# Optimization experiments

Hardware: AMD Instinct MI355X
Metric: run time of the kernel (lower is better)

Reference implementation:

```python
"""One inference step of a hybrid diffusion / flow-matching backbone (2 trunk layers).

Layer 0 (even): adaLN-modulated input -> single combined input projection whose columns are
partitioned between a Hyena order-2 gated bidirectional long convolution (512 channels) and
multi-head latent attention (4 heads, low-rank KV, decoupled 2-D axial rotary key); outputs
concatenated -> one output projection -> DeepNorm post-LayerNorm; then squared-ReLU MLP.
Layer 1 (odd): grouped FNet mixing (real part of the 2-D DFT over (positions, 128-channel group))
-> linear map -> DeepNorm post-LayerNorm; then squared-ReLU MLP.

Inputs:
  x_prompt       (BATCH, SEQ, D_MODEL)            context tokens of new requests (group i)
  x_sample       (DEC_BATCH, DEC_SEQ, D_MODEL)    noisy latent tokens (group ii), grid width GRID_W
  cache_l0_ckv   (DEC_BATCH, PAST_LEN, KV_LORA)   cached RMS-normalised compressed context KV (layer 0)
  cache_l0_krope (DEC_BATCH, PAST_LEN, QK_ROPE)   cached context decoupled rotary key (no position)
  c              (DEC_BATCH, D_MODEL)             conditioning vectors of the latent requests
  c_ctx          (D_MODEL,)                       learned context modulation vector
  followed by the weights.
Outputs (tuple):
  y_prompt (BATCH, SEQ, D_MODEL), y_sample (DEC_BATCH, DEC_SEQ, D_MODEL),
  ctx_ckv (BATCH, SEQ, KV_LORA), ctx_krope (BATCH, SEQ, QK_ROPE)
"""
import math
import jax, jax.numpy as jnp
from jax import lax

D_MODEL = 1024
BATCH = 16
SEQ = 256
DEPTH = 2
DEC_BATCH = 2
DEC_SEQ = 4096
PAST_LEN = 256

GRID_W = 64
HY_CH = D_MODEL // 2
FILT_BANDS = 16
FILT_EMB = 1 + 2 * FILT_BANDS
FILT_ORDER = 64
FAST_DECAY_PCT = 0.3
SLOW_DECAY_PCT = 1.5
DECAY_TARGET = 1e-2
MAX_DECAY = math.log(DECAY_TARGET) / FAST_DECAY_PCT
MIN_DECAY = math.log(DECAY_TARGET) / SLOW_DECAY_PCT
SHORT_CONV = 3
MLA_HEADS = 4
QK_NOPE = 128
QK_ROPE = 64
V_HEAD = 128
Q_LORA = D_MODEL // 4
KV_LORA = D_MODEL // 8
ROPE_THETA = 10000.0
Q_BLOCK = 128
FN_GROUPS = 8
FN_GROUP_CH = D_MODEL // FN_GROUPS
D_FF = 4 * D_MODEL
ALPHA = (2 * DEPTH) ** 0.25
BETA = (8 * DEPTH) ** -0.25
LN_EPS = 1e-5
RMS_EPS = 1e-6
W_IN0 = 3 * HY_CH + Q_LORA + KV_LORA + QK_ROPE
MIX_OUT0 = HY_CH + MLA_HEADS * V_HEAD


def layer_norm_plain(x):
    xf = x.astype(jnp.float32)
    mu = jnp.mean(xf, axis=-1, keepdims=True)
    var = jnp.mean(jnp.square(xf - mu), axis=-1, keepdims=True)
    return (xf - mu) * lax.rsqrt(var + LN_EPS)


def layer_norm(x, g, b):
    y = layer_norm_plain(x) * g.astype(jnp.float32) + b.astype(jnp.float32)
    return y.astype(x.dtype)


def rms_norm(x, g):
    xf = x.astype(jnp.float32)
    y = xf * lax.rsqrt(jnp.mean(jnp.square(xf), axis=-1, keepdims=True) + RMS_EPS)
    return (y * g.astype(jnp.float32)).astype(x.dtype)


def modulation(cond, w, b):
    m = jax.nn.silu(cond) @ w + b
    return jnp.split(m[:, None, :], 6, axis=-1)


def adaln(x, shift, scale):
    return (layer_norm_plain(x) * (1.0 + scale.astype(jnp.float32)) + shift.astype(jnp.float32)).astype(x.dtype)


def post_residual(x, out, gate, g, b):
    return layer_norm(ALPHA * x + gate * out, g, b)


def short_conv3(x, w, b):
    xp = jnp.pad(x, ((0, 0), (1, 1), (0, 0)))
    return xp[:, :-2] * w[0] + xp[:, 1:-1] * w[1] + xp[:, 2:] * w[2] + b


def hyena_filters(L, w1, b1, freq, w2, b2, w3):
    f32 = jnp.float32
    t = jnp.linspace(0.0, 1.0, L, dtype=f32)[:, None]
    w_ang = 2.0 * math.pi * jnp.arange(L, dtype=f32) / L
    bands = jnp.linspace(1e-4, FILT_BANDS - 1, FILT_BANDS, dtype=f32)
    ang = w_ang[:, None] * bands[None, :]
    z = jnp.concatenate([t, jnp.cos(ang), -jnp.sin(ang)], axis=-1)
    fr = freq.astype(f32)
    h = jnp.sin(fr * (z @ w1.astype(f32) + b1.astype(f32)))
    h = jnp.sin(fr * (h @ w2.astype(f32) + b2.astype(f32)))
    h = h @ w3.astype(f32)
    deltas = jnp.abs(jnp.linspace(MIN_DECAY, MAX_DECAY, HY_CH, dtype=f32))
    decay = jnp.exp(-t * deltas[None, :])
    h = h.reshape(L, 2, HY_CH) * decay[:, None, :]
    h = h / jnp.sum(jnp.abs(h), axis=(0, 1), keepdims=True)
    return h[:, 0], h[:, 1]


def long_conv_bidir(u, h_fwd, h_bwd, skip):
    L = u.shape[1]
    uf = u.astype(jnp.float32)
    k = jnp.concatenate([h_fwd, jnp.zeros((1, HY_CH), jnp.float32), h_bwd[1:][::-1]], axis=0)
    U = jnp.fft.rfft(uf, n=2 * L, axis=1)
    K = jnp.fft.rfft(k, n=2 * L, axis=0)
    y = jnp.fft.irfft(U * K[None], n=2 * L, axis=1)[:, :L]
    return y + uf * skip.astype(jnp.float32)


def hyena_mixer(p, conv_w, conv_b, hf_w1, hf_b1, hf_freq, hf_w2, hf_b2, hf_w3, hf_skip):
    L = p.shape[1]
    p = short_conv3(p, conv_w, conv_b)
    x0, x1, v = jnp.split(p, 3, axis=-1)
    h_fwd, h_bwd = hyena_filters(L, hf_w1, hf_b1, hf_freq, hf_w2, hf_b2, hf_w3)
    v = long_conv_bidir(v * x1, h_fwd, h_bwd, hf_skip).astype(p.dtype)
    return v * x0


def grid_rope_tables(L):
    rows = L // GRID_W
    f32 = jnp.float32
    row = jnp.repeat(jnp.arange(rows, dtype=f32), GRID_W)
    col = jnp.tile(jnp.arange(GRID_W, dtype=f32), rows)
    half = QK_ROPE // 2
    inv = 1.0 / (ROPE_THETA ** (jnp.arange(0, half, 2, dtype=f32) / half))
    ar = row[:, None] * inv[None, :]
    ac = col[:, None] * inv[None, :]
    ang = jnp.stack([ar, ar, ac, ac], axis=1).reshape(L, QK_ROPE)
    return jnp.cos(ang), jnp.sin(ang)


def apply_rope(x, cos, sin):
    xs = x.reshape(x.shape[:-1] + (2, 2, QK_ROPE // 4))
    x1, x2 = xs[..., 0, :], xs[..., 1, :]
    rot = jnp.stack([-x2, x1], axis=-2).reshape(x.shape)
    return (x * cos + rot * sin).astype(x.dtype)


def block_attention(q, k, v):
    b, lq, h, dk = q.shape
    nb = lq // Q_BLOCK
    scale = 1.0 / math.sqrt(dk)
    qb = q.reshape(b, nb, Q_BLOCK, h, dk).transpose(1, 0, 2, 3, 4)

    def attend(q_blk):
        s = jnp.einsum('bqhd,bkhd->bhqk', q_blk, k).astype(jnp.float32) * scale
        p = jax.nn.softmax(s, axis=-1)
        return jnp.einsum('bhqk,bkhd->bqhd', p.astype(v.dtype), v)

    ob = lax.map(attend, qb)
    return ob.transpose(1, 0, 2, 3, 4).reshape(b, lq, h, v.shape[-1])


def mla_query(q_c, q_norm, q_up):
    b, l, _ = q_c.shape
    q = (rms_norm(q_c, q_norm) @ q_up).reshape(b, l, MLA_HEADS, QK_NOPE + QK_ROPE)
    return q[..., :QK_NOPE], q[..., QK_NOPE:]


def mla_attend(q_nope, q_pe, kv_n, k_pe, kv_up):
    b, lk, _ = kv_n.shape
    kv = (kv_n @ kv_up).reshape(b, lk, MLA_HEADS, QK_NOPE + V_HEAD)
    k_nope, v = kv[..., :QK_NOPE], kv[..., QK_NOPE:]
    k_rope = jnp.broadcast_to(k_pe[:, :, None, :], (b, lk, MLA_HEADS, QK_ROPE)).astype(k_nope.dtype)
    k = jnp.concatenate([k_nope, k_rope], axis=-1)
    q = jnp.concatenate([q_nope, q_pe.astype(q_nope.dtype)], axis=-1)
    o = block_attention(q, k, v)
    return o.reshape(o.shape[0], o.shape[1], MLA_HEADS * V_HEAD)


def ab_front(x, mods, w_in, hyena_p):
    h = adaln(x, mods[0], mods[1])
    z = h @ w_in
    hy, q_c, kv_c, k_pe = jnp.split(z, [3 * HY_CH, 3 * HY_CH + Q_LORA, 3 * HY_CH + Q_LORA + KV_LORA], axis=-1)
    y_hy = hyena_mixer(hy, *hyena_p)
    return y_hy, q_c, kv_c, k_pe


def layer_ab_context(x, mods, w_in, hyena_p, mla_p, w_out, g, b):
    q_norm, q_up, kv_norm, kv_up = mla_p
    y_hy, q_c, kv_c, k_pe = ab_front(x, mods, w_in, hyena_p)
    q_nope, q_pe = mla_query(q_c, q_norm, q_up)
    kv_n = rms_norm(kv_c, kv_norm)
    y_mla = mla_attend(q_nope, q_pe, kv_n, k_pe, kv_up)
    out = jnp.concatenate([y_hy, y_mla.astype(y_hy.dtype)], axis=-1) @ w_out
    return post_residual(x, out, mods[2], g, b), kv_n, k_pe


def layer_ab_latent(x, mods, ctx_ckv, ctx_krope, w_in, hyena_p, mla_p, w_out, g, b):
    q_norm, q_up, kv_norm, kv_up = mla_p
    L = x.shape[1]
    y_hy, q_c, kv_c, k_pe = ab_front(x, mods, w_in, hyena_p)
    cos, sin = grid_rope_tables(L)
    q_nope, q_pe = mla_query(q_c, q_norm, q_up)
    q_pe = apply_rope(q_pe, cos[None, :, None, :], sin[None, :, None, :])
    k_pe = apply_rope(k_pe, cos[None], sin[None])
    kv_n = rms_norm(kv_c, kv_norm)
    kv_all = jnp.concatenate([kv_n, ctx_ckv.astype(kv_n.dtype)], axis=1)
    kpe_all = jnp.concatenate([k_pe, ctx_krope.astype(k_pe.dtype)], axis=1)
    y_mla = mla_attend(q_nope, q_pe, kv_all, kpe_all, kv_up)
    out = jnp.concatenate([y_hy, y_mla.astype(y_hy.dtype)], axis=-1) @ w_out
    return post_residual(x, out, mods[2], g, b)


def fourier_mix(h):
    b, l, d = h.shape
    hg = h.astype(jnp.float32).reshape(b, l, FN_GROUPS, FN_GROUP_CH)
    y = jnp.fft.fft2(hg, axes=(1, 3), norm='ortho').real
    return y.reshape(b, l, d).astype(h.dtype)


def layer_c(x, mods, w_out, g, b):
    h = adaln(x, mods[0], mods[1])
    out = fourier_mix(h) @ w_out
    return post_residual(x, out, mods[2], g, b)


def channel_mixer(x, mods, w1, w2, g, b):
    h = adaln(x, mods[3], mods[4])
    out = jnp.square(jax.nn.relu(h @ w1)) @ w2
    return post_residual(x, out, mods[5], g, b)


def setup_inputs(seed: int = 0) -> dict:
    key = jax.random.key(seed)
    ks = iter(jax.random.split(key, 48))
    f32 = jnp.float32

    def nrm(shape, scale):
        return jax.random.normal(next(ks), shape, f32) * scale

    def gain(n):
        return 1.0 + nrm((n,), 0.02)

    d = D_MODEL
    inp = {}
    inp['x_prompt'] = nrm((BATCH, SEQ, d), 1.0)
    inp['x_sample'] = nrm((DEC_BATCH, DEC_SEQ, d), 1.0)
    inp['cache_l0_ckv'] = nrm((DEC_BATCH, PAST_LEN, KV_LORA), 1.0)
    inp['cache_l0_krope'] = nrm((DEC_BATCH, PAST_LEN, QK_ROPE), 1.0)
    inp['c'] = nrm((DEC_BATCH, d), 1.0)
    inp['c_ctx'] = nrm((d,), 1.0)
    inp['l0_ada_w'] = nrm((d, 6 * d), d ** -0.5)
    inp['l0_ada_b'] = nrm((6 * d,), 0.02)
    inp['l0_w_in'] = nrm((d, W_IN0), d ** -0.5)
    inp['l0_conv_w'] = nrm((SHORT_CONV, 3 * HY_CH), SHORT_CONV ** -0.5)
    inp['l0_conv_b'] = nrm((3 * HY_CH,), 0.02)
    inp['l0_hf_w1'] = nrm((FILT_EMB, FILT_ORDER), FILT_EMB ** -0.5)
    inp['l0_hf_b1'] = nrm((FILT_ORDER,), 0.1)
    inp['l0_hf_freq'] = 1.0 + nrm((FILT_ORDER,), 0.1)
    inp['l0_hf_w2'] = nrm((FILT_ORDER, FILT_ORDER), FILT_ORDER ** -0.5)
    inp['l0_hf_b2'] = nrm((FILT_ORDER,), 0.1)
    inp['l0_hf_w3'] = nrm((FILT_ORDER, 2 * HY_CH), FILT_ORDER ** -0.5)
    inp['l0_hf_skip'] = nrm((HY_CH,), 0.5)
    inp['l0_q_norm'] = gain(Q_LORA)
    inp['l0_q_up'] = nrm((Q_LORA, MLA_HEADS * (QK_NOPE + QK_ROPE)), Q_LORA ** -0.5)
    inp['l0_kv_norm'] = gain(KV_LORA)
    inp['l0_kv_up'] = nrm((KV_LORA, MLA_HEADS * (QK_NOPE + V_HEAD)), KV_LORA ** -0.5)
    inp['l0_w_out'] = nrm((MIX_OUT0, d), BETA * MIX_OUT0 ** -0.5)
    inp['l0_ln1_g'] = gain(d)
    inp['l0_ln1_b'] = nrm((d,), 0.02)
    inp['l0_mlp_w1'] = nrm((d, D_FF), d ** -0.5)
    inp['l0_mlp_w2'] = nrm((D_FF, d), BETA * D_FF ** -0.5)
    inp['l0_ln2_g'] = gain(d)
    inp['l0_ln2_b'] = nrm((d,), 0.02)
    inp['l1_ada_w'] = nrm((d, 6 * d), d ** -0.5)
    inp['l1_ada_b'] = nrm((6 * d,), 0.02)
    inp['l1_w_out'] = nrm((d, d), BETA * d ** -0.5)
    inp['l1_ln1_g'] = gain(d)
    inp['l1_ln1_b'] = nrm((d,), 0.02)
    inp['l1_mlp_w1'] = nrm((d, D_FF), d ** -0.5)
    inp['l1_mlp_w2'] = nrm((D_FF, d), BETA * D_FF ** -0.5)
    inp['l1_ln2_g'] = gain(d)
    inp['l1_ln2_b'] = nrm((d,), 0.02)
    return inp


def reference(x_prompt, x_sample, cache_l0_ckv, cache_l0_krope, c, c_ctx,
              l0_ada_w, l0_ada_b, l0_w_in, l0_conv_w, l0_conv_b,
              l0_hf_w1, l0_hf_b1, l0_hf_freq, l0_hf_w2, l0_hf_b2, l0_hf_w3, l0_hf_skip,
              l0_q_norm, l0_q_up, l0_kv_norm, l0_kv_up, l0_w_out,
              l0_ln1_g, l0_ln1_b, l0_mlp_w1, l0_mlp_w2, l0_ln2_g, l0_ln2_b,
              l1_ada_w, l1_ada_b, l1_w_out, l1_ln1_g, l1_ln1_b,
              l1_mlp_w1, l1_mlp_w2, l1_ln2_g, l1_ln2_b):
    hyena_p = (l0_conv_w, l0_conv_b, l0_hf_w1, l0_hf_b1, l0_hf_freq, l0_hf_w2, l0_hf_b2, l0_hf_w3, l0_hf_skip)
    mla_p = (l0_q_norm, l0_q_up, l0_kv_norm, l0_kv_up)
    ada_w = (l0_ada_w, l1_ada_w)
    ada_b = (l0_ada_b, l1_ada_b)
    ln1 = ((l0_ln1_g, l0_ln1_b), (l1_ln1_g, l1_ln1_b))
    mlp = ((l0_mlp_w1, l0_mlp_w2), (l1_mlp_w1, l1_mlp_w2))
    ln2 = ((l0_ln2_g, l0_ln2_b), (l1_ln2_g, l1_ln2_b))

    xc, xs = x_prompt, x_sample
    ctx_ckv = None
    ctx_krope = None
    for l in range(DEPTH):
        mc = modulation(c_ctx[None, :], ada_w[l], ada_b[l])
        ms = modulation(c, ada_w[l], ada_b[l])
        g1, b1 = ln1[l]
        if l % 2 == 0:
            xc, ctx_ckv, ctx_krope = layer_ab_context(xc, mc, l0_w_in, hyena_p, mla_p, l0_w_out, g1, b1)
            xs = layer_ab_latent(xs, ms, cache_l0_ckv, cache_l0_krope, l0_w_in, hyena_p, mla_p, l0_w_out, g1, b1)
        else:
            xc = layer_c(xc, mc, l1_w_out, g1, b1)
            xs = layer_c(xs, ms, l1_w_out, g1, b1)
        w1, w2 = mlp[l]
        g2, b2 = ln2[l]
        xc = channel_mixer(xc, mc, w1, w2, g2, b2)
        xs = channel_mixer(xs, ms, w1, w2, g2, b2)
    return (xc, xs, ctx_ckv, ctx_krope)
```

## Files before the change

### kernel.hip

```cpp
#include <hip/hip_runtime.h>
#include <hip/hip_bf16.h>
#include <cstdio>
#include <cstdint>
#include <cmath>
namespace pg8 {
#define PG8_LAS __attribute__((address_space(3)))
typedef unsigned short bf16_t;
typedef short bf16x8 __attribute__((ext_vector_type(8)));
typedef float f32x4 __attribute__((ext_vector_type(4)));
typedef unsigned u32x4 __attribute__((ext_vector_type(4)));
constexpr int BM = 256, BK = 64, HALF = 128, HTB = HALF * BK * 2  , STAGE_BYTES = 8 * HTB, NXCD = 8, WGM = 8;

__host__ __device__ __forceinline__ int lds_byte(int r, int c) { const int st = (r >> 4) * 2 + (c >> 5), rr = r & 15, cc = c & 31, ob = rr * 64 + cc * 2; return st * 1024 + (ob ^ (((ob >> 9) & 1) << 5)); }
__host__ __device__ __forceinline__ void stage_rc(int b, int& R, int& C) { const int st = b / 1024, sb = b % 1024, swz = sb ^ (((sb >> 9) & 1) << 5); R = (st >> 1) * 16 + swz / 64; C = (st & 1) * 32 + (swz % 64) / 2; }
__host__ __device__ __forceinline__ int perm32(int rho) { const int n = rho >> 4, i = rho & 15; return 8 * (i >> 2) + 4 * n + (i & 3); }

struct Unit { int pm, pn; };
struct Gemm { const bf16_t* A; const bf16_t* Bt; int M, N, K; };

struct StaticOrder {
    int nM, nN, nwg, G, c;
    __host__ __device__ void init(int M, int N, int G_, int c_) { nM = M / BM; nN = N / BM; nwg = nM * nN; G = G_; c = c_; }
    __host__ __device__ bool next(int i, Unit& u) const {
        const long L = (long)i * G + c; if (L >= nwg) return false;
        int wgid = (int)L; { const int q = nwg / NXCD, r = nwg % NXCD, xcd = wgid % NXCD, off = wgid / NXCD; wgid = (xcd < r ? xcd * (q + 1) : r * (q + 1) + (xcd - r) * q) + off; }
        const int nig = WGM * nN, gid = wgid / nig, fm = gid * WGM, gsz = (nM - fm) < WGM ? (nM - fm) : WGM;
        u.pm = fm + ((wgid % nig) % gsz); u.pn = (wgid % nig) / gsz; return true;
    }
    __device__ __forceinline__ void a_ready(const Unit&) const {}
    __device__ __forceinline__ void done(const Unit&) const {}
};

__device__ __forceinline__ unsigned cvt_pk_bf16(float lo, float hi) { unsigned r; asm volatile("v_cvt_pk_bf16_f32 %0, %1, %2" : "=v"(r) : "v"(lo), "v"(hi)); return r; }
template <class Epi, class Sched, bool ALIGN_EPI = false, bool SP2 = false>
__device__ __forceinline__ void gemm_phase(PG8_LAS unsigned char* lds, const Gemm g, const Sched& S, const Epi& E, const int tid) {
    const int wid = __builtin_amdgcn_readfirstlane(tid >> 6), lane = tid & 63, wr = wid >> 2, wc = wid & 3, fr = lane & 15, fq = lane >> 4;
    const int K = g.K, nt = K / BK;
    unsigned voffA[2], voffB[2];
#pragma unroll
    for (int i = 0; i < 2; ++i) { int R, C; stage_rc(tid * 16 + i * 8192, R, C); const int Rb = Epi::PERM ? ((R & ~31) + perm32(R & 31)) : R;
        voffA[i] = (unsigned)(R * K + C) * 2u; voffB[i] = (unsigned)(Rb * K + C) * 2u; }
    const size_t kstep = (size_t)(BK * 2);
    const size_t hstep = (size_t)HALF * K * 2;
    const size_t tstep = 2 * hstep;
    const unsigned ldsw = (unsigned)wid * 1024u;
    const int aoff = lds_byte(wr * 64 + fr, fq * 8), boff = lds_byte(wc * 32 + fr, fq * 8);
#define PG8_SA(b, h) (((b) * 2 + (h)) * HTB)
#define PG8_SB(b, h) ((4 + (b) * 2 + (h)) * HTB)
#define PG8_STAGE(bufoff, gbase, voff) do { _Pragma("unroll") for (int _i = 0; _i < 2; ++_i) \
        __builtin_amdgcn_global_load_lds((const unsigned*)((const char*)(gbase) + (voff)[_i]), (PG8_LAS unsigned*)(lds + (bufoff) + ldsw + _i * 8192), 16, 0, 0); } while (0)
#define PG8_LDA(dst, b, h) do { _Pragma("unroll") for (int m = 0; m < 4; ++m) _Pragma("unroll") for (int k = 0; k < 2; ++k) dst[m][k] = *(const PG8_LAS bf16x8*)(lds + PG8_SA(b, h) + aoff + m * 2048 + k * 1024); } while (0)
#define PG8_LDB(dst, b, h) do { _Pragma("unroll") for (int n = 0; n < 2; ++n) _Pragma("unroll") for (int k = 0; k < 2; ++k) dst[n][k] = *(const PG8_LAS bf16x8*)(lds + PG8_SB(b, h) + boff + n * 2048 + k * 1024); } while (0)
#define PG8_MMA(ai, bj, At, Bt) do { __builtin_amdgcn_s_setprio(1); _Pragma("unroll") for (int m = 0; m < 4; ++m) _Pragma("unroll") for (int n = 0; n < 2; ++n) _Pragma("unroll") for (int k = 0; k < 2; ++k) \
        acc[ai][bj][m][n] = __builtin_amdgcn_mfma_f32_16x16x32_bf16(Bt[n][k], At[m][k], acc[ai][bj][m][n], 0, 0, 0); __builtin_amdgcn_s_setprio(0); } while (0)
#define PG8_WAIT_V(n) asm volatile("s_waitcnt vmcnt(" #n ")" ::: "memory")
#define PG8_WAIT_L(n) asm volatile("s_waitcnt lgkmcnt(" #n ")" ::: "memory")
#define PG8_BAR __builtin_amdgcn_s_barrier()
#define PG8_SCHED __builtin_amdgcn_sched_barrier(0)
    Unit cur, nxt; int ui = 0;
    if (!S.next(0, cur)) return;
    f32x4 acc[2][2][4][2];
#pragma unroll
    for (int a = 0; a < 2; ++a)
#pragma unroll
        for (int b = 0; b < 2; ++b)
#pragma unroll
            for (int m = 0; m < 4; ++m)
#pragma unroll
                for (int n = 0; n < 2; ++n) acc[a][b][m][n] = (f32x4){0.f, 0.f, 0.f, 0.f};
    bf16x8 At[4][2], B0[2][2], B1[2][2];
    const char* cA = (const char*)g.A + (size_t)cur.pm * tstep; const char* cB = (const char*)g.Bt + (size_t)cur.pn * tstep;
    S.a_ready(cur);
    if constexpr (SP2) {
        PG8_STAGE(PG8_SB(0, 0), cB, voffB); PG8_STAGE(PG8_SB(0, 1), cB + hstep, voffB); PG8_STAGE(PG8_SA(0, 0), cA, voffA); PG8_STAGE(PG8_SA(0, 1), cA + hstep, voffA);
        if (wr == 1) PG8_BAR;
        PG8_WAIT_V(2); PG8_BAR;
        PG8_STAGE(PG8_SB(1, 0), cB + kstep, voffB); PG8_STAGE(PG8_SA(1, 0), cA + kstep, voffA); PG8_STAGE(PG8_SB(1, 1), cB + hstep + kstep, voffB);
        PG8_WAIT_V(6); PG8_BAR;
    } else {
        PG8_STAGE(PG8_SB(0, 0), cB, voffB); PG8_STAGE(PG8_SA(0, 0), cA, voffA); PG8_STAGE(PG8_SB(0, 1), cB + hstep, voffB); PG8_STAGE(PG8_SA(0, 1), cA + hstep, voffA);
        if (wr == 1) PG8_BAR;
        PG8_WAIT_V(4); PG8_BAR;
        PG8_STAGE(PG8_SB(1, 0), cB + kstep, voffB); PG8_STAGE(PG8_SA(1, 0), cA + kstep, voffA); PG8_STAGE(PG8_SB(1, 1), cB + hstep + kstep, voffB);
        PG8_WAIT_V(6); PG8_BAR;
    }
    for (;;) {
        const bool has_next = S.next(ui + 1, nxt);
        const char* nA = has_next ? (const char*)g.A + (size_t)nxt.pm * tstep : cA; const char* nB = has_next ? (const char*)g.Bt + (size_t)nxt.pn * tstep : cB;
        for (int t = 0; t < nt; t += 2) {
            const bool last = (t == nt - 2);
            const char* a1 = cA + (size_t)(t + 1) * kstep;
            const char* a2 = last ? nA : cA + (size_t)(t + 2) * kstep; const char* b2 = last ? nB : cB + (size_t)(t + 2) * kstep;
            const char* a3 = a2 + kstep; const char* b3 = b2 + kstep;
            if (last && has_next) S.a_ready(nxt);
            if constexpr (SP2) {
            PG8_LDB(B0, 0, 0); PG8_LDB(B1, 0, 1); PG8_SCHED; PG8_LDA(At, 0, 0); PG8_STAGE(PG8_SA(1, 1), a1 + hstep, voffA);
            PG8_WAIT_V(8); PG8_WAIT_L(0); PG8_BAR; PG8_MMA(0, 0, At, B0); PG8_MMA(0, 1, At, B1); PG8_BAR; PG8_SCHED;
            PG8_LDA(At, 0, 1); PG8_STAGE(PG8_SB(0, 0), b2, voffB); PG8_STAGE(PG8_SB(0, 1), b2 + hstep, voffB); PG8_STAGE(PG8_SA(0, 0), a2, voffA);
            PG8_WAIT_V(8); PG8_WAIT_L(0); PG8_BAR; PG8_MMA(1, 0, At, B0); PG8_MMA(1, 1, At, B1); PG8_BAR; PG8_SCHED;
            PG8_LDB(B0, 1, 0); PG8_LDB(B1, 1, 1); PG8_SCHED; PG8_LDA(At, 1, 0); PG8_STAGE(PG8_SA(0, 1), a2 + hstep, voffA);
            PG8_WAIT_V(8); PG8_WAIT_L(0); PG8_BAR; PG8_MMA(0, 0, At, B0); PG8_MMA(0, 1, At, B1); PG8_BAR; PG8_SCHED;
            PG8_LDA(At, 1, 1); PG8_STAGE(PG8_SB(1, 0), b3, voffB); PG8_STAGE(PG8_SB(1, 1), b3 + hstep, voffB); PG8_STAGE(PG8_SA(1, 0), a3, voffA);
            PG8_WAIT_V(8); PG8_WAIT_L(0); PG8_BAR; PG8_MMA(1, 0, At, B0); PG8_MMA(1, 1, At, B1); PG8_BAR; PG8_SCHED;
            } else {
            PG8_LDB(B0, 0, 0); PG8_SCHED; PG8_LDA(At, 0, 0); PG8_STAGE(PG8_SA(1, 1), a1 + hstep, voffA);
            PG8_WAIT_L(8); PG8_BAR; PG8_WAIT_L(0); PG8_MMA(0, 0, At, B0); PG8_BAR; PG8_SCHED;
            PG8_LDB(B1, 0, 1); PG8_STAGE(PG8_SB(0, 0), b2, voffB);
            PG8_BAR; PG8_WAIT_L(0); PG8_MMA(0, 1, At, B1); PG8_BAR;
            PG8_LDA(At, 0, 1); PG8_STAGE(PG8_SA(0, 0), a2, voffA);
            PG8_BAR; PG8_WAIT_L(0); PG8_MMA(1, 0, At, B0); PG8_BAR; PG8_SCHED;
            PG8_STAGE(PG8_SB(0, 1), b2 + hstep, voffB);
            PG8_WAIT_V(6); PG8_BAR; PG8_MMA(1, 1, At, B1); PG8_BAR;
            PG8_LDB(B0, 1, 0); PG8_SCHED; PG8_LDA(At, 1, 0); PG8_STAGE(PG8_SA(0, 1), a2 + hstep, voffA);
            PG8_WAIT_L(8); PG8_BAR; PG8_WAIT_L(0); PG8_MMA(0, 0, At, B0); PG8_BAR; PG8_SCHED;
            PG8_LDB(B1, 1, 1); PG8_STAGE(PG8_SB(1, 0), b3, voffB);
            PG8_BAR; PG8_WAIT_L(0); PG8_MMA(0, 1, At, B1); PG8_BAR;
            PG8_LDA(At, 1, 1); PG8_STAGE(PG8_SA(1, 0), a3, voffA);
            PG8_BAR; PG8_WAIT_L(0); PG8_MMA(1, 0, At, B0); PG8_BAR; PG8_SCHED;
            PG8_STAGE(PG8_SB(1, 1), b3 + hstep, voffB);
            PG8_WAIT_V(6); PG8_BAR; PG8_MMA(1, 1, At, B1); PG8_BAR;
            }
        }
        if constexpr (ALIGN_EPI) { if (wr == 0) PG8_BAR; }
        if constexpr (!Epi::AFTER_DRAIN) { E(acc, cur, wr, wc, fr, fq); S.done(cur); }
        if (!has_next) break;
#pragma unroll
        for (int a = 0; a < 2; ++a)
#pragma unroll
            for (int b = 0; b < 2; ++b)
#pragma unroll
                for (int m = 0; m < 4; ++m)
#pragma unroll
                    for (int n = 0; n < 2; ++n) acc[a][b][m][n] = (f32x4){0.f, 0.f, 0.f, 0.f};
        cur = nxt; cA = nA; cB = nB; ++ui;
        if constexpr (ALIGN_EPI) { if (wr == 1) PG8_BAR; }
    }
    PG8_WAIT_V(0);
    if constexpr (!ALIGN_EPI) { if (wr == 0) PG8_BAR; }
    PG8_BAR;
    if constexpr (Epi::AFTER_DRAIN) { E.fused(acc, cur, wr, wc, fr, fq, lds, wid, lane); S.done(cur); }
#undef PG8_SA
#undef PG8_SB
#undef PG8_STAGE
#undef PG8_LDA
#undef PG8_LDB
#undef PG8_MMA
#undef PG8_WAIT_V
#undef PG8_WAIT_L
#undef PG8_BAR
#undef PG8_SCHED
}
}
#ifndef PG8_SP2
#define PG8_SP2 true
#endif
#ifndef PG8_ALIGN
#define PG8_ALIGN true
#endif
#ifndef MK_PER_PHASE
#define MK_PER_PHASE 0
#endif

constexpr int DM = 1024, FF = 4096;
constexpr int LP = 256, BP = 16, LS = 4096, BS = 2, PAST = 256;
constexpr int NP = BP * LP;
constexpr int NSR = BS * LS;
constexpr int MT = NP + NSR;
constexpr int MKV = MT + BS * PAST;
constexpr int LKS = LS + PAST;
constexpr int HY = 512, NH = 4, DQK = 192, DNOPE = 128, DROPE = 64, DVH = 128, QL = 256, KVL = 128;
constexpr int WINP = 2048;
constexpr float LN_EPS = 1e-5f, RMS_EPS = 1e-6f, ALPHA = 1.41421356237309515f;
constexpr int NPHASE = 17;

constexpr int att_shm_bytes = 2 * 16384 + 2 * 24576 + 2048 + 8 * 8 * 1024;
constexpr size_t MiB = 1u << 20, KiB = 1024;
constexpr size_t WS_CTL = 0, CTL_ZERO_BYTES = 1 * MiB;
constexpr size_t WS_MODS = 1 * MiB;
constexpr size_t WS_D256 = 1 * MiB + 256 * KiB;
constexpr size_t WS_H2 = 1 * MiB + 512 * KiB;
constexpr size_t WS_FPART_S = 3 * MiB;
constexpr size_t WS_FPART_P = 3 * MiB + 256 * KiB;
constexpr size_t WS_WIN_T = 4 * MiB, WS_QUP_T = 8 * MiB, WS_KVUP_T = 8 * MiB + 512 * KiB, WS_WOUT0_T = 9 * MiB;
constexpr size_t WS_W1_0 = 11 * MiB, WS_W2_0 = 19 * MiB, WS_W1_1 = 27 * MiB, WS_W2_1 = 35 * MiB, WS_WFOLD_T = 43 * MiB;
constexpr size_t WS_T = 48 * MiB;
constexpr size_t WS_FT_S = 48 * MiB, WS_FT_P = 64 * MiB, WS_UT_S = 65 * MiB, WS_UT_P = 73 * MiB;
constexpr size_t WS_W1T = 80 * MiB, WS_CBD = 82 * MiB;
constexpr size_t WS_D4096 = 96 * MiB;
constexpr size_t WS_KF_S = 96 * MiB, WS_KF_P = 109 * MiB, WS_V_S = 115 * MiB, WS_V_P = 124 * MiB;
constexpr size_t WS_H = 128 * MiB;
constexpr size_t WS_P = 152 * MiB, WS_ZS = 188 * MiB, WS_QN = 212 * MiB, WS_KVN = 218 * MiB, WS_Q = 225 * MiB, WS_X0 = 243 * MiB;
constexpr size_t WS_HID = 152 * MiB, WS_UV = 152 * MiB;
constexpr size_t WS_END = 256 * MiB;
constexpr int CW_TMO = 0, CW_Q = 64, CW_BAR = 4096, CW_ATT = 16384;
constexpr size_t WS_APART = 152 * MiB; constexpr int APART_F = 8 * 4 * 16 * 64 + 8 * 128;

constexpr int RING_BYTES = 131072, LDSCTL_OFF = 160 * 1024 - 512, MISC_OFF = LDSCTL_OFF + 320, LDS_BYTES = 160 * 1024;
static_assert(att_shm_bytes <= LDSCTL_OFF, "attention scratch fits below the LDS control words");

#define GAS __attribute__((address_space(1)))
#define LAS __attribute__((address_space(3)))
typedef unsigned short bf16;
typedef unsigned v4u __attribute__((ext_vector_type(4)));
typedef unsigned v2u __attribute__((ext_vector_type(2)));
typedef float f32x4 __attribute__((ext_vector_type(4)));
typedef GAS unsigned gu32;
#define RLX_AGENT __ATOMIC_RELAXED, __HIP_MEMORY_SCOPE_AGENT
#define LDS_WAIT() asm volatile("s_waitcnt lgkmcnt(0)" ::: "memory")
__device__ __forceinline__ unsigned f2bf(float f) { unsigned u = __builtin_bit_cast(unsigned, f); return (u + 0x7fffu + ((u >> 16) & 1u)) >> 16; }
__device__ __forceinline__ unsigned pk2(float lo, float hi) { return f2bf(lo) | (f2bf(hi) << 16); }
__device__ __forceinline__ float bf2f(unsigned short b) { return __builtin_bit_cast(float, (unsigned)b << 16); }
__device__ __forceinline__ float wave_sum(float v) {
#pragma unroll
    for (int o = 1; o < 64; o <<= 1) v += __shfl_xor(v, o);
    return v;
}
__device__ __forceinline__ float fsin_rev(float rev) { return __builtin_amdgcn_sinf(__builtin_amdgcn_fractf(rev)); }
__device__ __forceinline__ float fcos_rev(float rev) { return __builtin_amdgcn_cosf(__builtin_amdgcn_fractf(rev)); }
constexpr float INV_2PI = 0.15915494309189535f;
__device__ __forceinline__ float fexp(float x) { return __builtin_amdgcn_exp2f(x * 1.4426950408889634f); }

__device__ __forceinline__ int fresh_lane() { int l; asm volatile("v_mbcnt_lo_u32_b32 %0, -1, 0\n\tv_mbcnt_hi_u32_b32 %0, -1, %0" : "=v"(l)); return l; }
#define XB_TMO      128
#define XB_XCNT(j)  (256  + 64 * (j))
#define XB_XSUB(j)  (1280 + 64 * (j))
#define XB_XGEN(j)  (2304 + 64 * (j))
#define XB_TOP      3328
#define XB_TOPGEN   3392
#define XCD_BAR_WORDS 3456
#define XB_SPIN_CAP (1u << 23)
__device__ __forceinline__ unsigned xb_ld(unsigned* p)              { return __hip_atomic_load(p, __ATOMIC_RELAXED, __HIP_MEMORY_SCOPE_AGENT); }
__device__ __forceinline__ unsigned xb_add(unsigned* p, unsigned v) { return __hip_atomic_fetch_add(p, v, __ATOMIC_RELAXED, __HIP_MEMORY_SCOPE_AGENT); }
__device__ __forceinline__ unsigned xb_xcc_id() { return (unsigned)__builtin_amdgcn_s_getreg((3 << 11) | 20) & 0xFu; }
#define XB_SPIN(cond, bar) do { unsigned _sp = 0; while (cond) { __builtin_amdgcn_s_sleep(1); \
    if ((++_sp & 255u) == 0u) { if (xb_ld(&(bar)[XB_TMO])) break; if (_sp > XB_SPIN_CAP) { atomicAdd(&(bar)[XB_TMO], 1u); break; } } } } while (0)
struct XcdBarrier { unsigned* bar; unsigned x; volatile LAS unsigned* st; };
__device__ __forceinline__ XcdBarrier xcd_barrier_post(unsigned* bar, volatile LAS unsigned* st) {
    XcdBarrier b; b.bar = bar; b.x = xb_xcc_id(); b.st = st;
    if (threadIdx.x == 0) (void)xb_add(&bar[XB_XCNT(b.x)], 1u);
    return b;
}
__device__ __forceinline__ void xcd_barrier_complete(unsigned* bar, unsigned x, unsigned& nloc, unsigned& nx) {
    const unsigned G = gridDim.x * gridDim.y * gridDim.z;
    unsigned sum, cnt, mine, sp = 0u;
    for (;;) {
        sum = 0u; cnt = 0u; mine = 0u;
#pragma unroll
        for (unsigned j = 0; j < 16; ++j) { const unsigned c = xb_ld(&bar[XB_XCNT(j)]); sum += c; cnt += (c > 0u) ? 1u : 0u; mine = (j == x) ? c : mine; }
        if (sum == G) break;
        __builtin_amdgcn_s_sleep(1);
        if ((++sp & 255u) == 0u) { if (xb_ld(&bar[XB_TMO])) break; if (sp > XB_SPIN_CAP) { atomicAdd(&bar[XB_TMO], 1u); break; } }
    }
    nloc = mine > 0u ? mine : 1u; nx = cnt > 0u ? cnt : 1u;
}
__device__ __forceinline__ void xcd_barrier(const XcdBarrier& b) {
    asm volatile("s_waitcnt vmcnt(0)" ::: "memory");
    __syncthreads();
    if (threadIdx.x == 0) {
        unsigned* bar = b.bar;
        __builtin_amdgcn_s_waitcnt(0);
        unsigned nloc = b.st[0], nx = b.st[1];
        if (nloc == 0u) { xcd_barrier_complete(bar, b.x, nloc, nx); b.st[0] = nloc; b.st[1] = nx; }
        const unsigned old = xb_add(&bar[XB_XSUB(b.x)], 1u);
        const unsigned gen = old / nloc;
        if (old + 1u == (gen + 1u) * nloc) {
            __builtin_amdgcn_fence(__ATOMIC_RELEASE, "agent");
            asm volatile("s_waitcnt vmcnt(0)" ::: "memory");
            const unsigned og = xb_add(&bar[XB_TOP], 1u);
            const unsigned tg = og / nx;
            if (og + 1u == (tg + 1u) * nx) xb_add(&bar[XB_TOPGEN], 1u);
            else XB_SPIN(xb_ld(&bar[XB_TOPGEN]) == tg, bar);
            __builtin_amdgcn_fence(__ATOMIC_ACQUIRE, "agent");
            xb_add(&bar[XB_XGEN(b.x)], 1u);
            asm volatile("s_waitcnt vmcnt(0)" ::: "memory");
        } else {
            XB_SPIN(xb_ld(&bar[XB_XGEN(b.x)]) == gen, bar);
            __builtin_amdgcn_fence(__ATOMIC_ACQUIRE, "agent");
            asm volatile("s_waitcnt vmcnt(0)" ::: "memory");
        }
    }
    __syncthreads();
}

struct Args { const float* in[38]; float* out; unsigned char* ws; int ph_lo, ph_hi, li, pad; };
enum { I_XP = 0, I_XS, I_CKV, I_CKR, I_C, I_CCTX, I_ADA0_W, I_ADA0_B, I_WIN, I_CONVW, I_CONVB, I_HFW1, I_HFB1, I_HFFREQ, I_HFW2, I_HFB2, I_HFW3, I_HFSKIP,
       I_QNORM, I_QUP, I_KVNORM, I_KVUP, I_WOUT0, I_LN1G0, I_LN1B0, I_W1_0, I_W2_0, I_LN2G0, I_LN2B0, I_ADA1_W, I_ADA1_B, I_WOUT1, I_LN1G1, I_LN1B1, I_W1_1, I_W2_1, I_LN2G1, I_LN2B1 };
constexpr size_t OUT_CKV = (size_t)MT * DM, OUT_CKR = OUT_CKV + (size_t)NP * KVL;

__device__ __forceinline__ int req_of_row(int m) { return m < NP ? 0 : 1 + (m - NP) / LS; }

using pg8::f32x4; using pg8::Unit; using pg8::BM; using pg8::HALF; using pg8::cvt_pk_bf16;
typedef unsigned u32x4 __attribute__((ext_vector_type(4)));
__device__ __forceinline__ u32x4 pack8(const f32x4& a, const f32x4& b) { u32x4 w; w.x = cvt_pk_bf16(a[0], a[1]); w.y = cvt_pk_bf16(a[2], a[3]); w.z = cvt_pk_bf16(b[0], b[1]); w.w = cvt_pk_bf16(b[2], b[3]); return w; }

struct EpiWin {
    static constexpr bool PERM = true, AFTER_DRAIN = false;
    bf16* P; float* ZS;
    __device__ __forceinline__ void operator()(const f32x4 (&acc)[2][2][4][2], const Unit& u, int wr, int wc, int fr, int fq) const {
        const int row0 = u.pm * BM + wr * 64 + fr, colt = u.pn * BM + wc * 32 + 8 * fq;
#pragma unroll
        for (int ai = 0; ai < 2; ++ai)
#pragma unroll
            for (int m = 0; m < 4; ++m) { const int row = row0 + ai * HALF + m * 16;
#pragma unroll
                for (int bj = 0; bj < 2; ++bj) { const int col = colt + bj * HALF;
                    if (u.pn < 6) *(u32x4*)(P + (size_t)row * 1536 + col) = pack8(acc[ai][bj][m][0], acc[ai][bj][m][1]);
                    else { float* d = ZS + (size_t)row * 512 + (col - 1536); *(f32x4*)d = acc[ai][bj][m][0]; *(f32x4*)(d + 4) = acc[ai][bj][m][1]; } } }
    }
};
struct EpiStore {
    static constexpr bool PERM = true, AFTER_DRAIN = false;
    bf16* O; int ld;
    __device__ __forceinline__ void operator()(const f32x4 (&acc)[2][2][4][2], const Unit& u, int wr, int wc, int fr, int fq) const {
        const int row0 = u.pm * BM + wr * 64 + fr, colt = u.pn * BM + wc * 32 + 8 * fq;
#pragma unroll
        for (int ai = 0; ai < 2; ++ai)
#pragma unroll
            for (int m = 0; m < 4; ++m) { const int row = row0 + ai * HALF + m * 16;
#pragma unroll
                for (int bj = 0; bj < 2; ++bj) *(u32x4*)(O + (size_t)row * ld + colt + bj * HALF) = pack8(acc[ai][bj][m][0], acc[ai][bj][m][1]); }
    }
};
struct EpiKV {
    static constexpr bool PERM = true, AFTER_DRAIN = false;
    bf16 *KFs, *KFp, *Vs, *Vp;
    __device__ __forceinline__ void operator()(const f32x4 (&acc)[2][2][4][2], const Unit& u, int wr, int wc, int fr, int fq) const {
        const int m0 = u.pm * BM; bf16* kf; bf16* vv; int lk, key0, b;
        if (m0 < NP) { b = m0 / LP; key0 = 0; lk = LP; kf = KFp; vv = Vp; }
        else if (m0 < MT) { b = (m0 - NP) / LS; key0 = (m0 - NP) % LS; lk = LKS; kf = KFs; vv = Vs; }
        else { b = (m0 - MT) / PAST; key0 = LS + (m0 - MT) % PAST; lk = LKS; kf = KFs; vv = Vs; }
        const int h = u.pn;
        int rloc = wr * 64 + fr, c8 = wc * 32 + 8 * fq; asm volatile("" : "+v"(rloc), "+v"(c8));
#pragma unroll
        for (int ai = 0; ai < 2; ++ai)
#pragma unroll
            for (int m = 0; m < 4; ++m) { const int key = key0 + rloc + ai * HALF + m * 16; const size_t kr = (size_t)(b * NH + h) * lk + key;
                *(u32x4*)(kf + kr * DQK + c8) = pack8(acc[ai][0][m][0], acc[ai][0][m][1]);
                *(u32x4*)(vv + kr * DVH + c8) = pack8(acc[ai][1][m][0], acc[ai][1][m][1]); }
    }
};
struct EpiRes {
    static constexpr bool PERM = false, AFTER_DRAIN = false;
    const float* xp; const float* xs; const float* gate;
    float* T;
    __device__ __forceinline__ void operator()(const f32x4 (&acc)[2][2][4][2], const Unit& u, int wr, int wc, int fr, int fq) const {
        const int m0 = u.pm * BM, row0 = m0 + wr * 64 + fr, col0 = u.pn * BM + wc * 32 + 4 * fq;
        const float* g = gate + (size_t)req_of_row(m0) * 6144;
        f32x4 gv[2][2];
#pragma unroll
        for (int bj = 0; bj < 2; ++bj)
#pragma unroll
            for (int n = 0; n < 2; ++n) gv[bj][n] = *(const f32x4*)(g + col0 + bj * HALF + n * 16);
#pragma unroll
        for (int ai = 0; ai < 2; ++ai)
#pragma unroll
            for (int m = 0; m < 4; ++m) { const int row = row0 + ai * HALF + m * 16;
                const float* xr = (row < NP) ? xp + (size_t)row * DM : xs + (size_t)(row - NP) * DM;
#pragma unroll
                for (int bj = 0; bj < 2; ++bj)
#pragma unroll
                    for (int n = 0; n < 2; ++n) { const int col = col0 + bj * HALF + n * 16; const f32x4 xv = *(const f32x4*)(xr + col);
                        *(f32x4*)(T + (size_t)row * DM + col) = xv * ALPHA + gv[bj][n] * acc[ai][bj][m][n]; } }
    }
};
struct EpiUp {
    static constexpr bool PERM = true, AFTER_DRAIN = false;
    bf16* H;
    __device__ __forceinline__ void operator()(const f32x4 (&acc)[2][2][4][2], const Unit& u, int wr, int wc, int fr, int fq) const {
        const int row0 = u.pm * BM + wr * 64 + fr, colt = u.pn * BM + wc * 32 + 8 * fq;
#pragma unroll
        for (int ai = 0; ai < 2; ++ai)
#pragma unroll
            for (int m = 0; m < 4; ++m) { const int row = row0 + ai * HALF + m * 16;
#pragma unroll
                for (int bj = 0; bj < 2; ++bj) { f32x4 a = acc[ai][bj][m][0], b = acc[ai][bj][m][1];
#pragma unroll
                    for (int e = 0; e < 4; ++e) { const float x = fmaxf(a[e], 0.f), y = fmaxf(b[e], 0.f); a[e] = x * x; b[e] = y * y; }
                    *(u32x4*)(H + (size_t)row * FF + colt + bj * HALF) = pack8(a, b); } }
    }
};
struct EpiDft {
    static constexpr bool PERM = true, AFTER_DRAIN = false;
    bf16* UV; int L, tokbase;
    __device__ __forceinline__ void operator()(const f32x4 (&acc)[2][2][4][2], const Unit& u, int wr, int wc, int fr, int fq) const {
        const int rho0 = u.pm * BM + wr * 64 + fr, n0 = u.pn * BM + wc * 32 + 8 * fq, hl = L >> 1;
#pragma unroll
        for (int ai = 0; ai < 2; ++ai)
#pragma unroll
            for (int m = 0; m < 4; ++m) { const int rho = rho0 + ai * HALF + m * 16; const int part = rho > hl ? 1 : 0; const int k = part ? rho - hl : rho;
#pragma unroll
                for (int bj = 0; bj < 2; ++bj) { const int n = n0 + bj * HALF, b = n >> 10, c = n & 1023;
                    const f32x4 a0 = acc[ai][bj][m][0], a1 = acc[ai][bj][m][1];
                    bf16* r1 = UV + (size_t)(tokbase + b * L + k) * 2048 + part * 1024 + c;
                    *(u32x4*)r1 = pack8(a0, a1);
                    if (k != 0 && k != hl) { bf16* r2 = UV + (size_t)(tokbase + b * L + (L - k)) * 2048 + part * 1024 + c;
                        *(u32x4*)r2 = part ? pack8(-a0, -a1) : pack8(a0, a1); }
                    else if (part == 0) *(u32x4*)(r1 + 1024) = (u32x4){0u, 0u, 0u, 0u}; } }
    }
};

namespace att {
using bf16x8 = __attribute__((ext_vector_type(8))) short;
using s16x4  = __attribute__((ext_vector_type(4))) short;
using f32x16 = __attribute__((ext_vector_type(16))) float;
constexpr int DK = 192, DV = 128, NW = 8, QBLK = 32, KVBLK = 64;
constexpr float SCALE = 0.07216878364870322f;
constexpr float THR = 8.f;
constexpr int SHM_V = KVBLK * DV * 2, SHM_K = KVBLK * DK * 2, SHM_QR = 2 * SHM_V + 2 * SHM_K + NW * 64 * 4, NQR = 4  , SHM_ATTN = SHM_QR + NW * (12 - NQR) * 1024;
#define KSWZ(row, colB) ((row) * 384 + ((colB) ^ (((row) & 7) << 4)))
#define SBAR() __builtin_amdgcn_sched_barrier(0)
__device__ __forceinline__ int crow(int r, int hi) { return (r & 3) + 8 * (r >> 2) + 4 * hi; }
__device__ __forceinline__ unsigned cvtpk(float lo, float hi) { unsigned r; asm volatile("v_cvt_pk_bf16_f32 %0, %1, %2" : "=v"(r) : "v"(lo), "v"(hi)); return r; }
__device__ __forceinline__ void partialSM(f32x16& p0, f32x16& p1, float& m_reg, float& mn, float& alpha) {
  constexpr float C = SCALE * 1.4426950408889634f;
  float pmax = p0[0];
#pragma unroll
  for (int r = 1; r < 16; ++r) pmax = fmaxf(pmax, p0[r]);
#pragma unroll
  for (int r = 0; r < 16; ++r) pmax = fmaxf(pmax, p1[r]);
  { auto rr = __builtin_amdgcn_permlane32_swap(__float_as_uint(pmax), __float_as_uint(pmax), false, false);
    pmax = fmaxf(__uint_as_float(rr[0]), __uint_as_float(rr[1])); }
  if (__builtin_expect(__all(pmax - m_reg <= THR / SCALE), 1)) { mn = m_reg; alpha = 1.f; }
  else { mn = fmaxf(m_reg, pmax); alpha = __builtin_amdgcn_exp2f((m_reg - mn) * C); m_reg = mn; }
  float mnC = -mn * C;
#pragma unroll
  for (int r = 0; r < 16; ++r) p0[r] = fmaf(p0[r], C, mnC);
#pragma unroll
  for (int r = 0; r < 16; ++r) p1[r] = fmaf(p1[r], C, mnC);
#pragma unroll
  for (int r = 0; r < 16; ++r) p0[r] = __builtin_amdgcn_exp2f(p0[r]);
}
__device__ __forceinline__ void finishSM(f32x16& p0, f32x16& p1, float alpha, float& l_reg, bf16x8& pa0, bf16x8& pa1, bf16x8& pa2, bf16x8& pa3) {
#pragma unroll
  for (int r = 0; r < 16; ++r) p1[r] = __builtin_amdgcn_exp2f(p1[r]);
  float ps = 0;
#pragma unroll
  for (int r = 0; r < 16; ++r) ps += p0[r];
#pragma unroll
  for (int r = 0; r < 16; ++r) ps += p1[r];
  { auto rr = __builtin_amdgcn_permlane32_swap(__float_as_uint(ps), __float_as_uint(ps), false, false);
    ps = __uint_as_float(rr[0]) + __uint_as_float(rr[1]); }
  l_reg = l_reg * alpha + ps;
#define PK4(P, BASE, OUT) do { unsigned a0 = cvtpk(P[BASE + 0], P[BASE + 1]), a1 = cvtpk(P[BASE + 2], P[BASE + 3]);   \
    unsigned b0 = cvtpk(P[BASE + 4], P[BASE + 5]), b1 = cvtpk(P[BASE + 6], P[BASE + 7]);                              \
    auto r0 = __builtin_amdgcn_permlane32_swap(a0, b0, false, false); auto r1 = __builtin_amdgcn_permlane32_swap(a1, b1, false, false); \
    u32x4 w = {r0[0], r1[0], r0[1], r1[1]}; OUT = __builtin_bit_cast(bf16x8, w); } while (0)
  PK4(p0, 0, pa0); PK4(p0, 8, pa1); PK4(p1, 0, pa2); PK4(p1, 8, pa3);
#undef PK4
}
__device__ __forceinline__ void qkt(f32x16& p0, f32x16& p1, const LAS char* Ks, const bf16x8* qr, const LAS char* qrl, int r32, int hi) {
  p0 = f32x16{}; p1 = f32x16{};
#pragma unroll
  for (int d0 = 0; d0 < 12; ++d0) { const int cb = (d0 * 16 + hi * 8) * 2;
    bf16x8 b0 = *reinterpret_cast<const LAS bf16x8*>(Ks + KSWZ(r32, cb));
    bf16x8 b1 = *reinterpret_cast<const LAS bf16x8*>(Ks + KSWZ(32 + r32, cb));
    const bf16x8 qf = d0 < NQR ? qr[d0 < NQR ? d0 : 0] : *reinterpret_cast<const LAS bf16x8*>(qrl + (d0 - NQR) * 1024);
    p0 = __builtin_amdgcn_mfma_f32_32x32x16_bf16(b0, qf, p0, 0, 0, 0);
    p1 = __builtin_amdgcn_mfma_f32_32x32x16_bf16(b1, qf, p1, 0, 0, 0); }
}
__device__ __forceinline__ int v_st(int k, int c) { const int kk = (k & ~0xC) | ((k & 4) << 1) | ((k & 8) >> 1); return ((kk >> 3) * 4 + (c >> 5)) * 512 + ((kk & 7) * 32 + (c & 31)) * 2; }
__device__ __forceinline__ int v_rd_base(int lane) { return ((lane & 3) << 3) | (((lane >> 2) & 3) << 6) | (((lane >> 4) & 1) << 5) | (((lane >> 5) & 1) << 8); }
constexpr int v_rd_off(int d0, int ks, int half) { return d0 * 512 + ks * 4096 + half * 2048; }
template <int OFF> __device__ __forceinline__ s16x4 tr_read(int vb) {
  s16x4 r; asm volatile("ds_read_b64_tr_b16 %0, %1 offset:%2" : "=&v"(r) : "v"(vb), "i"(OFF) : "memory"); return r;
}
template <int D0> __device__ __forceinline__ void pv_one(f32x16& od, int vb, bf16x8 pa0, bf16x8 pa1, bf16x8 pa2, bf16x8 pa3) {
  const s16x4 l0 = tr_read<v_rd_off(D0, 0, 0)>(vb), h0 = tr_read<v_rd_off(D0, 0, 1)>(vb), l1 = tr_read<v_rd_off(D0, 1, 0)>(vb), h1 = tr_read<v_rd_off(D0, 1, 1)>(vb);
  const s16x4 l2 = tr_read<v_rd_off(D0, 2, 0)>(vb), h2 = tr_read<v_rd_off(D0, 2, 1)>(vb), l3 = tr_read<v_rd_off(D0, 3, 0)>(vb), h3 = tr_read<v_rd_off(D0, 3, 1)>(vb);
  asm volatile("s_waitcnt lgkmcnt(0)" ::: "memory"); SBAR();
#define PK(L, H) (bf16x8){L[0], L[1], L[2], L[3], H[0], H[1], H[2], H[3]}
  od = __builtin_amdgcn_mfma_f32_32x32x16_bf16(pa0, PK(l0, h0), od, 0, 0, 0);
  od = __builtin_amdgcn_mfma_f32_32x32x16_bf16(pa1, PK(l1, h1), od, 0, 0, 0);
  od = __builtin_amdgcn_mfma_f32_32x32x16_bf16(pa2, PK(l2, h2), od, 0, 0, 0);
  od = __builtin_amdgcn_mfma_f32_32x32x16_bf16(pa3, PK(l3, h3), od, 0, 0, 0);
#undef PK
}
__device__ __forceinline__ void pv_d0(f32x16* o, int vb, bf16x8 pa0, bf16x8 pa1, bf16x8 pa2, bf16x8 pa3) {
  pv_one<0>(o[0], vb, pa0, pa1, pa2, pa3); pv_one<1>(o[1], vb, pa0, pa1, pa2, pa3); pv_one<2>(o[2], vb, pa0, pa1, pa2, pa3); pv_one<3>(o[3], vb, pa0, pa1, pa2, pa3);
}
constexpr int LDQ = 768, LDK = DK, LDV = DV, LDO = 1024;
__device__ __forceinline__ void attn_dense_body(const bf16* __restrict__ Qb, const bf16* __restrict__ Kh, const bf16* __restrict__ Vh, bf16* __restrict__ Ob, int seq, int pos0, LAS char* lds, const int tid, float* part, unsigned* cnt, volatile LAS unsigned* misc) {
  const int wid = tid >> 6, lane = tid & 63, r32 = lane & 31, hi = lane >> 5;
  LAS char* V_lds = lds; LAS char* K_lds = lds + 2 * SHM_V;
  LAS float* ws = (LAS float*)(lds + 2 * SHM_V + 2 * SHM_K) + wid * 64; LAS float* li_l = ws; LAS float* al_l = ws + 32;
  float m_reg = -1e30f, l_reg = 0; f32x16 o[4] = {}; bf16x8 qr[NQR];
  const LAS char* qrl = lds + SHM_QR + wid * (12 - NQR) * 1024 + lane * 16;
  const bf16* Qw = Qb + (long)(wid * QBLK + r32) * LDQ + hi * 8;
#pragma unroll
  for (int d0 = 0; d0 < NQR; ++d0) qr[d0] = *reinterpret_cast<const bf16x8*>(Qw + d0 * 16);
  LAS char* qw = lds + SHM_QR + wid * (12 - NQR) * 1024 + lane * 16;
#pragma unroll
  for (int d0 = NQR; d0 < 8; ++d0) *(LAS bf16x8*)(qw + (d0 - NQR) * 1024) = *reinterpret_cast<const bf16x8*>(Qw + d0 * 16);
  {
    bf16x8 f0 = *reinterpret_cast<const bf16x8*>(Qw + 128), f1 = *reinterpret_cast<const bf16x8*>(Qw + 144), f2 = *reinterpret_cast<const bf16x8*>(Qw + 160), f3 = *reinterpret_cast<const bf16x8*>(Qw + 176);
    if (pos0 >= 0) { const int pos = pos0 + wid * QBLK + r32; const float pr = (float)(pos >> 6), pc = (float)(pos & 63);
#pragma unroll
      for (int i = 0; i < 8; ++i) { const float inv = __builtin_amdgcn_exp2f(-(float)(8 * hi + i) * (13.287712379549449f / 16.0f));
        { const float rev = pr * inv * INV_2PI, cs = fcos_rev(rev), sn = fsin_rev(rev); const float a = bf2f((unsigned short)f0[i]), b = bf2f((unsigned short)f1[i]);
          f0[i] = (short)f2bf(a * cs - b * sn); f1[i] = (short)f2bf(b * cs + a * sn); }
        { const float rev = pc * inv * INV_2PI, cs = fcos_rev(rev), sn = fsin_rev(rev); const float a = bf2f((unsigned short)f2[i]), b = bf2f((unsigned short)f3[i]);
          f2[i] = (short)f2bf(a * cs - b * sn); f3[i] = (short)f2bf(b * cs + a * sn); } } }
    *(LAS bf16x8*)(qw + (8 - NQR) * 1024) = f0; *(LAS bf16x8*)(qw + (9 - NQR) * 1024) = f1; *(LAS bf16x8*)(qw + (10 - NQR) * 1024) = f2; *(LAS bf16x8*)(qw + (11 - NQR) * 1024) = f3;
  }
  const int sr = tid >> 4, sc = (tid & 15) * 8, vst0 = v_st(sr, sc), vst1 = v_st(32 + sr, sc);
  const int kr = tid >> 3, kc = tid & 7, kgo = kr * LDK + kc * 8, kst = KSWZ(kr, kc * 16);
  const int vb0 = (int)(unsigned)(uintptr_t)V_lds + v_rd_base(lane);
  bf16x8 vs0, vs1, ks0, ks1, ks2;
#define SLOAD(k0) do { vs0 = *reinterpret_cast<const bf16x8*>(&Vh[(long)((k0) + sr) * LDV + sc]); vs1 = *reinterpret_cast<const bf16x8*>(&Vh[(long)((k0) + 32 + sr) * LDV + sc]); \
    ks0 = *reinterpret_cast<const bf16x8*>(&Kh[(long)(k0) * LDK + kgo]); ks1 = *reinterpret_cast<const bf16x8*>(&Kh[(long)(k0) * LDK + kgo + 64]); \
    ks2 = *reinterpret_cast<const bf16x8*>(&Kh[(long)(k0) * LDK + kgo + 128]); } while (0)
#define SWRITE(b) do { *(LAS bf16x8*)(V_lds + (b) * SHM_V + vst0) = vs0; *(LAS bf16x8*)(V_lds + (b) * SHM_V + vst1) = vs1; \
    *(LAS bf16x8*)(K_lds + (b) * SHM_K + kst) = ks0; *(LAS bf16x8*)(K_lds + (b) * SHM_K + kst + 128) = ks1; *(LAS bf16x8*)(K_lds + (b) * SHM_K + kst + 256) = ks2; } while (0)
#define SWAIT() asm volatile("s_waitcnt vmcnt(0)" ::: "memory")
#define RESC(a) do { if (__any((a) < 1.f)) { if (hi == 0) al_l[r32] = (a); asm volatile("s_waitcnt lgkmcnt(0)" ::: "memory"); \
    _Pragma("unroll") for (int d = 0; d < 4; ++d) _Pragma("unroll") for (int r = 0; r < 16; ++r) o[d][r] *= al_l[crow(r, hi)]; } } while (0)
  f32x16 pA0, pA1, pB0, pB1; float mnA, mnB, alA, alB; bf16x8 pa0, pa1, pa2, pa3; const int NT = seq / KVBLK;
  SLOAD(0); SWAIT(); SWRITE(0); __syncthreads();
  qkt(pA0, pA1, K_lds, qr, qrl, r32, hi); partialSM(pA0, pA1, m_reg, mnA, alA);
  SLOAD(KVBLK);
  SWAIT(); SWRITE(1); __syncthreads();
  for (int j = 1; j + 1 < NT; j += 2) {
    SBAR(); qkt(pB0, pB1, K_lds + SHM_K, qr, qrl, r32, hi);
    finishSM(pA0, pA1, alA, l_reg, pa0, pa1, pa2, pa3); SBAR();
    SLOAD((j + 1) * KVBLK); SBAR();
    pv_d0(o, vb0, pa0, pa1, pa2, pa3); partialSM(pB0, pB1, m_reg, mnB, alB);
    __syncthreads(); SWAIT(); SWRITE(0);
    RESC(alB); __syncthreads();
    SBAR(); qkt(pA0, pA1, K_lds, qr, qrl, r32, hi);
    finishSM(pB0, pB1, alB, l_reg, pa0, pa1, pa2, pa3); SBAR();
    SLOAD((j + 2) * KVBLK); SBAR();
    pv_d0(o, vb0 + SHM_V, pa0, pa1, pa2, pa3); partialSM(pA0, pA1, m_reg, mnA, alA);
    __syncthreads(); SWAIT(); SWRITE(1);
    RESC(alA); __syncthreads();
  }
  SBAR(); qkt(pB0, pB1, K_lds + SHM_K, qr, qrl, r32, hi);
  finishSM(pA0, pA1, alA, l_reg, pa0, pa1, pa2, pa3); SBAR();
  pv_d0(o, vb0, pa0, pa1, pa2, pa3); partialSM(pB0, pB1, m_reg, mnB, alB);
  __syncthreads(); RESC(alB);
  finishSM(pB0, pB1, alB, l_reg, pa0, pa1, pa2, pa3); SBAR();
  pv_d0(o, vb0 + SHM_V, pa0, pa1, pa2, pa3);
  bf16* Ow = Ob + (long)(wid * QBLK) * LDO;
  bool write_out = true; float g1 = 1.f;
  if (part) {
    if (tid == 0) misc[1] = __hip_atomic_fetch_add(cnt, 1u, __ATOMIC_RELAXED, __HIP_MEMORY_SCOPE_AGENT);
    __syncthreads();
    const unsigned ticket = misc[1];
    float* po = part + (size_t)wid * (4 * 16 * 64) + lane; float* pml = part + 8 * 4 * 16 * 64 + wid * 128 + lane;
    if (ticket == 0u) {
#pragma unroll
      for (int d0 = 0; d0 < 4; ++d0)
#pragma unroll
        for (int r = 0; r < 16; ++r) po[(d0 * 16 + r) * 64] = o[d0][r];
      pml[0] = m_reg; pml[64] = l_reg;
      asm volatile("s_waitcnt vmcnt(0)" ::: "memory"); __syncthreads();
      if (tid == 0) { __builtin_amdgcn_fence(__ATOMIC_RELEASE, "agent"); asm volatile("s_waitcnt vmcnt(0)" ::: "memory"); __hip_atomic_store(cnt + 1, 1u, __ATOMIC_RELAXED, __HIP_MEMORY_SCOPE_AGENT); }
      write_out = false;
    } else {
      if (tid == 0) { unsigned sp = 0; while (__hip_atomic_load(cnt + 1, __ATOMIC_RELAXED, __HIP_MEMORY_SCOPE_AGENT) == 0u) { __builtin_amdgcn_s_sleep(2); if (++sp > (1u << 22)) break; }
        __builtin_amdgcn_fence(__ATOMIC_ACQUIRE, "agent"); asm volatile("s_waitcnt vmcnt(0)" ::: "memory"); }
      __syncthreads();
      constexpr float C = SCALE * 1.4426950408889634f;
      const float m2 = pml[0], l2 = pml[64]; const float mn = fmaxf(m_reg, m2);
      const float f1 = __builtin_amdgcn_exp2f((m_reg - mn) * C), f2 = __builtin_amdgcn_exp2f((m2 - mn) * C); const float il = __builtin_amdgcn_rcpf(l_reg * f1 + l2 * f2);
      if (hi == 0) { li_l[r32] = f1 * il; al_l[r32] = f2 * il; } asm volatile("s_waitcnt lgkmcnt(0)" ::: "memory");
#pragma unroll
      for (int r = 0; r < 16; ++r) { const float ga = li_l[crow(r, hi)], gb = al_l[crow(r, hi)];
#pragma unroll
        for (int d0 = 0; d0 < 4; ++d0) o[d0][r] = o[d0][r] * ga + po[(d0 * 16 + r) * 64] * gb; }
      g1 = 0.f;
    }
  }
  if (write_out) {
    if (g1 != 0.f) {
      if (hi == 0) li_l[r32] = l_reg; asm volatile("s_waitcnt lgkmcnt(0)" ::: "memory");
#pragma unroll
      for (int r = 0; r < 16; ++r) { const float rl = __builtin_amdgcn_rcpf(li_l[crow(r, hi)]);
#pragma unroll
        for (int d0 = 0; d0 < 4; ++d0) o[d0][r] *= rl; }
    }
#pragma unroll
    for (int r = 0; r < 16; ++r) { const int orow = crow(r, hi);
#pragma unroll
      for (int d0 = 0; d0 < 4; ++d0) Ow[(long)orow * LDO + d0 * 32 + r32] = (bf16)f2bf(o[d0][r]); }
  }
  __syncthreads();
#undef SLOAD
#undef SWRITE
#undef SWAIT
#undef RESC
}
#undef KSWZ
#undef SBAR
}
__device__ __forceinline__ void transpose_item(const float* W, int K, int N, bf16* WT, int ldk, LAS float* scr, int item, int lane) {
    const int nblk = N / 32, kb = item / nblk, nb = item % nblk, k0 = 64 * kb, n0 = 32 * nb;
#pragma unroll
    for (int i = 0; i < 32; ++i) { const int kk = 2 * i + (lane >> 5); scr[kk * 33 + (lane & 31)] = W[(size_t)(k0 + kk) * N + n0 + (lane & 31)]; }
    LDS_WAIT(); asm volatile("" ::: "memory");
    const int c = lane & 7;
#pragma unroll
    for (int j = 0; j < 4; ++j) { const int n = (lane >> 3) + 8 * j; const LAS float* s = scr + (8 * c) * 33 + n;
        v4u o; o.x = pk2(s[0 * 33], s[1 * 33]); o.y = pk2(s[2 * 33], s[3 * 33]); o.z = pk2(s[4 * 33], s[5 * 33]); o.w = pk2(s[6 * 33], s[7 * 33]);
        *(v4u*)(WT + (size_t)(n0 + n) * ldk + k0 + 8 * c) = o; }
    LDS_WAIT(); asm volatile("" ::: "memory");
}
constexpr int WI_L0 = 992 + 96 + 64 + 512 + 2 * 2048 + 512, WI_ALL = WI_L0 + 2 * 2048;
__device__ __forceinline__ void weight_item(const Args& args, unsigned char* ws, LAS float* scr, int idx, int lane) {
    constexpr int I0 = 992, I1 = 96, I2 = 64, I3 = 512, I4 = 2048;
    int r = idx, K, N, ldk; size_t off; const float* W;
    if (r < I0) { W = args.in[I_WIN]; K = 1024; N = 1984; ldk = 1024; off = WS_WIN_T; }
    else if ((r -= I0) < I1) { W = args.in[I_QUP]; K = 256; N = 768; ldk = 256; off = WS_QUP_T; }
    else if ((r -= I1) < I2) { W = args.in[I_KVUP]; K = 128; N = 1024; ldk = 256; off = WS_KVUP_T; }
    else if ((r -= I2) < I3) { W = args.in[I_WOUT0]; K = 1024; N = 1024; ldk = 1024; off = WS_WOUT0_T; }
    else if ((r -= I3) < I4) { W = args.in[I_W1_0]; K = 1024; N = 4096; ldk = 1024; off = WS_W1_0; }
    else if ((r -= I4) < I4) { W = args.in[I_W2_0]; K = 4096; N = 1024; ldk = 4096; off = WS_W2_0; }
    else if ((r -= I4) < I3) { W = args.in[I_WOUT1]; K = 1024; N = 1024; ldk = 1024; off = WS_W1T; }
    else if ((r -= I3) < I4) { W = args.in[I_W1_1]; K = 1024; N = 4096; ldk = 1024; off = WS_W1_1; }
    else { r -= I4; W = args.in[I_W2_1]; K = 4096; N = 1024; ldk = 4096; off = WS_W2_1; }
    transpose_item(W, K, N, (bf16*)(ws + off), ldk, scr, r, lane);
}
__device__ __forceinline__ void row_stats(const f32x4 (&v)[4], float& mean, float& rstd) {
    float s = 0.f;
#pragma unroll
    for (int j = 0; j < 4; ++j) s += (v[j][0] + v[j][1]) + (v[j][2] + v[j][3]);
    mean = wave_sum(s) * (1.f / DM); float q = 0.f;
#pragma unroll
    for (int j = 0; j < 4; ++j) { const f32x4 d = v[j] - mean; q += (d[0] * d[0] + d[1] * d[1]) + (d[2] * d[2] + d[3] * d[3]); }
    rstd = __builtin_amdgcn_rsqf(wave_sum(q) * (1.f / DM) + LN_EPS);
}
__device__ __forceinline__ void load_row(const float* p, int lane, f32x4 (&v)[4]) {
#pragma unroll
    for (int j = 0; j < 4; ++j) v[j] = ((const f32x4*)p)[lane + 64 * j];
}
__device__ __forceinline__ void adaln_store(const f32x4 (&v)[4], const float* shift, const float* scale, bf16* hrow, int lane) {
    float mean, rstd; row_stats(v, mean, rstd);
#pragma unroll
    for (int j = 0; j < 4; ++j) { const int c = 4 * lane + 256 * j; const f32x4 sc = *(const f32x4*)(scale + c), sh = *(const f32x4*)(shift + c);
        const f32x4 h = (v[j] - mean) * rstd * (sc + 1.0f) + sh;
        v2u w; w.x = pk2(h[0], h[1]); w.y = pk2(h[2], h[3]); *(v2u*)(hrow + c) = w; }
}
__device__ __forceinline__ void ln_affine(f32x4 (&v)[4], const float* g, const float* b, int lane) {
    float mean, rstd; row_stats(v, mean, rstd);
#pragma unroll
    for (int j = 0; j < 4; ++j) { const int c = 4 * lane + 256 * j; v[j] = (v[j] - mean) * rstd * *(const f32x4*)(g + c) + *(const f32x4*)(b + c); }
}
__device__ __forceinline__ void store_row(float* p, int lane, const f32x4 (&v)[4]) {
#pragma unroll
    for (int j = 0; j < 4; ++j) ((f32x4*)p)[lane + 64 * j] = v[j];
}

namespace hconv {
using bf16x8 = __attribute__((ext_vector_type(8))) short;
using f32x16 = __attribute__((ext_vector_type(16))) float;
constexpr int UB = 8256;
constexpr int SLOT = 16384 + 2 * UB;
__device__ __forceinline__ int crow(int r, int hi) { return (r & 3) + 8 * (r >> 2) + 4 * hi; }
__device__ __forceinline__ void item(const bf16* __restrict__ GRB, const bf16* __restrict__ UT, const float* __restrict__ FP, const float* __restrict__ skipv, const bf16* __restrict__ X0, bf16* __restrict__ YM,
                                     int ch0, LAS unsigned char* lds, const int tid, const int lane, const int wave) {
    for (int q = tid; q < 4 * 1024; q += 512) { const int ch = q >> 10, i = q & 1023; const v4u v = ((const v4u*)(GRB + (size_t)(ch0 + ch) * 8192))[i]; *(LAS v4u*)(lds + ch * SLOT + 16 * i) = v; }
    for (int q = tid; q < 4 * 1024; q += 512) { const int ch = q >> 10, b = (q >> 9) & 1, i = q & 511; const v4u v = ((const v4u*)(UT + ((size_t)b * HY + ch0 + ch) * LS))[i];
        *(LAS v4u*)(lds + ch * SLOT + 16384 + b * UB + 32 + 16 * i) = v; }
    if (tid < 32) { const int ch = tid >> 3, b = (tid >> 2) & 1, j = tid & 3; const v4u z = {0u, 0u, 0u, 0u};
        *(LAS v4u*)(lds + ch * SLOT + 16384 + b * UB + (j < 2 ? 16 * j : 32 + 8192 + 16 * (j - 2))) = z; }
    __syncthreads();
    {
        const int slot = wave & 3, khalf = wave >> 2;
        const LAS unsigned char* gr = lds + slot * SLOT; const LAS unsigned char* ubuf = gr + 16384;
        const int r = lane & 31, h = lane >> 5, c = r & 15, b = r >> 4, c0 = c & 1, c1 = c >> 1;
        const LAS unsigned char* ap = gr + 992 + 16 * h - 32 * r + khalf * (129 * 32);
        const LAS unsigned char* bp = ubuf + b * UB + 16 * h + 4 * c1 + khalf * (129 * 32);
        const unsigned sh = 16u * (unsigned)c0;
        const int ch = ch0 + slot;
        const float nsum = wave_sum(FP[ch * 64 + lane] + FP[(HY + ch) * 64 + lane]); const float inv_norm = 1.f / nsum; const float skn = skipv[ch] * nsum;
        const LAS bf16* ul = (const LAS bf16*)(ubuf + b * UB + 32);
        f32x16 acc[8];
#pragma unroll
        for (int Q = 0; Q < 8; ++Q)
#pragma unroll
            for (int g = 0; g < 16; ++g) acc[Q][g] = khalf ? 0.f : skn * bf2f(ul[16 * (32 * Q + crow(g, h)) + c]);
        int nks = khalf ? 128 : 129; asm volatile("" : "+s"(nks));
        for (int ks = 0; ks < nks; ++ks) {
            const LAS unsigned* bq = (const LAS unsigned*)bp;
            const unsigned d0 = bq[0], d1 = bq[1], d2 = bq[2], d3 = bq[3], d4 = bq[4];
            u32x4 bw; bw.x = __builtin_amdgcn_alignbit(d1, d0, sh); bw.y = __builtin_amdgcn_alignbit(d2, d1, sh); bw.z = __builtin_amdgcn_alignbit(d3, d2, sh); bw.w = __builtin_amdgcn_alignbit(d4, d3, sh);
            const bf16x8 bf = __builtin_bit_cast(bf16x8, bw);
#pragma unroll
            for (int Q = 0; Q < 8; ++Q) { const bf16x8 af = *(const LAS bf16x8*)(ap + 1024 * (7 - Q)); acc[Q] = __builtin_amdgcn_mfma_f32_32x32x16_bf16(af, bf, acc[Q], 0, 0, 0); }
            ap += 32; bp += 32;
        }
        asm volatile("s_waitcnt lgkmcnt(0)" ::: "memory");
        __syncthreads();
        LAS f32x4* xch = (LAS f32x4*)(lds + slot * SLOT);
        if (khalf) {
#pragma unroll
            for (int Q = 0; Q < 8; ++Q)
#pragma unroll
                for (int g4 = 0; g4 < 4; ++g4) xch[(Q * 4 + g4) * 64 + lane] = (f32x4){acc[Q][4 * g4], acc[Q][4 * g4 + 1], acc[Q][4 * g4 + 2], acc[Q][4 * g4 + 3]};
        }
        __syncthreads();
        if (!khalf) {
#pragma unroll
            for (int Q = 0; Q < 8; ++Q)
#pragma unroll
                for (int g4 = 0; g4 < 4; ++g4) { const f32x4 o = xch[(Q * 4 + g4) * 64 + lane]; acc[Q][4 * g4] += o[0]; acc[Q][4 * g4 + 1] += o[1]; acc[Q][4 * g4 + 2] += o[2]; acc[Q][4 * g4 + 3] += o[3]; }
        }
        asm volatile("s_waitcnt lgkmcnt(0)" ::: "memory");
        __syncthreads();
        if (!khalf) {
            LAS bf16* yl = (LAS bf16*)(lds + slot * SLOT);
#pragma unroll
            for (int Q = 0; Q < 8; ++Q)
#pragma unroll
                for (int g = 0; g < 16; ++g) { const int t = 16 * (32 * Q + crow(g, h)) + c; yl[b * LS + t] = (bf16)f2bf(acc[Q][g] * inv_norm); }
        }
    }
    __syncthreads();
    for (int q = tid; q < 2 * LS; q += 512) { const int b = q >> 12, t = q & (LS - 1); const size_t row = (size_t)NP + (size_t)b * LS + t;
        const v2u xv = *(const v2u*)(X0 + row * HY + ch0);
        const float y0 = bf2f(*(const LAS bf16*)(lds + 0 * SLOT + 2 * q)), y1 = bf2f(*(const LAS bf16*)(lds + 1 * SLOT + 2 * q)), y2 = bf2f(*(const LAS bf16*)(lds + 2 * SLOT + 2 * q)), y3 = bf2f(*(const LAS bf16*)(lds + 3 * SLOT + 2 * q));
        v2u o; o.x = pk2(y0 * bf2f((unsigned short)(xv.x & 0xffffu)), y1 * bf2f((unsigned short)(xv.x >> 16))); o.y = pk2(y2 * bf2f((unsigned short)(xv.y & 0xffffu)), y3 * bf2f((unsigned short)(xv.y >> 16)));
        *(v2u*)(YM + row * DM + ch0) = o; }
    __syncthreads();
}
static_assert(4 * SLOT <= LDSCTL_OFF, "four channel slots fit in LDS");
}

__global__ void __launch_bounds__(512, 2) fwd_kernel(Args args) {
    extern __shared__ __attribute__((aligned(16))) unsigned char lds_raw[];
    LAS unsigned char* lds = (LAS unsigned char*)lds_raw;
    volatile LAS unsigned* MISC = (volatile LAS unsigned*)(lds + MISC_OFF);
    const int wave = __builtin_amdgcn_readfirstlane((int)threadIdx.x >> 6);
    const int G = gridDim.x; const int bx = blockIdx.x; const int vcu = (G % 8 == 0) ? (bx % 8) * (G / 8) + bx / 8 : bx;
    const int gw = vcu * 8 + wave, NGW = G * 8, NGT = G * 512;
#define FRESH() const int lane = fresh_lane(); const int tid = wave * 64 + lane; const int gt = vcu * 512 + tid; (void)gt
    unsigned char* ws = args.ws;
    gu32* ctl = (gu32*)(ws + WS_CTL);
    float* MODS = (float*)(ws + WS_MODS);
    float* X = args.out;
    float* T = (float*)(ws + WS_T);
    bf16* HB = (bf16*)(ws + WS_H);
    for (int u = threadIdx.x; u < (LDS_BYTES - LDSCTL_OFF) / 4; u += 512) ((LAS unsigned*)(lds + LDSCTL_OFF))[u] = 0u;
    __syncthreads();
    XcdBarrier bar; bar.bar = (unsigned*)(ctl + CW_BAR) + args.li * XCD_BAR_WORDS; bar.x = 0; bar.st = nullptr;
    if (!MK_PER_PHASE) bar = xcd_barrier_post((unsigned*)(ctl + CW_BAR) + args.li * XCD_BAR_WORDS, MISC + 8);
    const int lo = args.ph_lo, hi = args.ph_hi;
#ifndef NO_CONV
#define NO_CONV 0
#endif
#ifndef NO_ATT
#define NO_ATT 0
#endif
#ifndef PHASE_MASK
#define PHASE_MASK 0x1FFFF
#endif
#define IN(k) ((((PHASE_MASK) >> (k)) & 1) && lo <= (k) && (k) < hi)
#define SEAM(k) do { if (IN(k) && IN((k) + 1)) xcd_barrier(bar); } while (0)

    if (IN(0)) {
        FRESH();
        asm volatile("; ==== PHASE 0 ====");
        for (int it = bx; it < 192; it += G) {
            const int layer = it / 96, cb = it % 96, col = cb * 64 + lane;
            LAS float* sil = (LAS float*)lds; LAS float* red = (LAS float*)(lds + 12288);
            for (int i = tid; i < 3072; i += 512) { const int r = i >> 10, k = i & 1023; const float c = (r == 0) ? args.in[I_CCTX][k] : args.in[I_C][(r - 1) * DM + k]; sil[i] = c / (1.f + fexp(-c)); }
            __syncthreads();
            const float* W = args.in[layer ? I_ADA1_W : I_ADA0_W]; float a0 = 0.f, a1 = 0.f, a2 = 0.f;
#pragma unroll 8
            for (int kk = 0; kk < 128; ++kk) { const int k = wave * 128 + kk; const float w = W[(size_t)k * 6144 + col]; a0 += sil[k] * w; a1 += sil[1024 + k] * w; a2 += sil[2048 + k] * w; }
            red[(wave * 3 + 0) * 64 + lane] = a0; red[(wave * 3 + 1) * 64 + lane] = a1; red[(wave * 3 + 2) * 64 + lane] = a2;
            __syncthreads();
            if (tid < 192) { const int r = tid >> 6, l = tid & 63; float s = 0.f;
#pragma unroll
                for (int w = 0; w < 8; ++w) s += red[(w * 3 + r) * 64 + l];
                MODS[(size_t)(layer * 3 + r) * 6144 + cb * 64 + l] = s + args.in[layer ? I_ADA1_B : I_ADA0_B][cb * 64 + l]; }
            __syncthreads();
        }
        {
            LAS float* scr = (LAS float*)(lds + wave * 16384);
            for (int it = gw; it < WI_L0; it += NGW) weight_item(args, ws, scr, it, lane);
        }
        for (int i = gt; i < 2048 * 128; i += NGT) { const int kp = i >> 7, c8 = (i & 127) * 8; const int part = kp >> 10, kq = kp & 1023, g = kq >> 7, cp = kq & 127; unsigned w[4] = {0u, 0u, 0u, 0u};
            if ((c8 >> 7) == g) {
#pragma unroll
                for (int e = 0; e < 8; e += 2) { const float r0 = (float)((cp * ((c8 + e) & 127)) & 127) * (1.f / 128.f), r1 = (float)((cp * ((c8 + e + 1) & 127)) & 127) * (1.f / 128.f);
                    const float a = (part ? -__builtin_amdgcn_sinf(r0) : __builtin_amdgcn_cosf(r0)) * 0.08838834764831845f, b = (part ? -__builtin_amdgcn_sinf(r1) : __builtin_amdgcn_cosf(r1)) * 0.08838834764831845f;
                    w[e >> 1] = pk2(a, b); } }
            ((v4u*)(ws + WS_CBD))[i] = (v4u){w[0], w[1], w[2], w[3]}; }
        {
            const v4u z = {0u, 0u, 0u, 0u};
            for (int i = gt; i < 8192 + 16384 + MKV * 16; i += NGT) {
                if (i < 8192) ((v4u*)(ws + WS_WIN_T + (size_t)1984 * 2048))[i] = z;
                else if (i < 8192 + 16384) { const int j = i - 8192; *(v4u*)(ws + WS_KVUP_T + (size_t)(j >> 4) * 512 + 256 + (j & 15) * 16) = z; }
                else { const int j = i - 8192 - 16384; *(v4u*)(ws + WS_KVN + (size_t)(j >> 4) * 512 + 256 + (j & 15) * 16) = z; }
            }
        }
        for (int i = gt; i < 65536; i += NGT) { const int rho = i >> 8, l = i & 255; const int k = rho > 128 ? rho - 128 : rho; const float rev = (float)((k * l) & 255) * (1.f / 256.f);
            ((bf16*)(ws + WS_D256))[i] = (bf16)f2bf((rho > 128 ? __builtin_amdgcn_sinf(rev) : __builtin_amdgcn_cosf(rev)) * 0.0625f); }
        {
            float* H2 = (float*)(ws + WS_H2);
            const float* w1 = args.in[I_HFW1]; const float* w2 = args.in[I_HFW2];
            const float b1 = args.in[I_HFB1][lane], b2 = args.in[I_HFB2][lane], fr = args.in[I_HFFREQ][lane];
            for (int R = gw; R < LS + LP; R += NGW) {
                const int L = R < LS ? LS : LP, l = R < LS ? R : R - LS;
                const float t = (float)l / (float)(L - 1);
                const float wang = (6.283185307179586f * (float)l) / (float)L;
                const int j = lane & 15; const float band = 1e-4f + (float)j * ((15.0f - 1e-4f) / 15.0f);
                const float ang = wang * band, rev = ang * INV_2PI;
                const float zl = (lane < 16) ? fcos_rev(rev) : -fsin_rev(rev);
                float p1 = b1 + t * w1[lane];
#pragma unroll
                for (int i = 0; i < 32; ++i) p1 += __shfl(zl, i) * w1[(1 + i) * 64 + lane];
                const float h1 = sinf(fr * p1);
                float p2 = b2;
#pragma unroll 16
                for (int i = 0; i < 64; ++i) p2 += __shfl(h1, i) * w2[i * 64 + lane];
                H2[(size_t)R * 64 + lane] = sinf(fr * p2);
            }
        }
    }
    SEAM(0);

    if (IN(1)) {
        FRESH();
        asm volatile("; ==== PHASE 1 ====");
        for (int m = gw; m < MT; m += NGW) {
            const float* xr = m < NP ? args.in[I_XP] + (size_t)m * DM : args.in[I_XS] + (size_t)(m - NP) * DM;
            const float* md = MODS + (size_t)req_of_row(m) * 6144;
            f32x4 v[4]; load_row(xr, lane, v); adaln_store(v, md, md + 1024, HB + (size_t)m * DM, lane);
        }
        {
            const float* H2 = (const float*)(ws + WS_H2); const float* w3 = args.in[I_HFW3];
            LAS float* w3l = (LAS float*)(lds + wave * 16384);
            for (int it = gw; it < 68 * 32; it += NGW) {
                const int lb = it >> 5, cg = it & 31; const bool smp = lb < 64; const int L = smp ? LS : LP; const int l = (smp ? lb : lb - 64) * 64 + lane; const int R = lb * 64 + lane;
#pragma unroll
                for (int q = 0; q < 32; ++q) { const int o = 2 * q + (lane >> 5); w3l[(lane & 31) * 68 + o] = w3[o * 1024 + cg * 32 + (lane & 31)]; }
                float h2[64];
#pragma unroll
                for (int q = 0; q < 16; ++q) { const f32x4 x = ((const f32x4*)(H2 + (size_t)R * 64))[q]; h2[4 * q] = x[0]; h2[4 * q + 1] = x[1]; h2[4 * q + 2] = x[2]; h2[4 * q + 3] = x[3]; }
                LDS_WAIT(); asm volatile("" ::: "memory");
                const float t = (float)l / (float)(L - 1);
                float* FP = (float*)(ws + (smp ? WS_FPART_S : WS_FPART_P));
                for (int cc = 0; cc < 32; ++cc) {
                    const int col = cg * 32 + cc, ch = col & 511, half = col >> 9;
                    float a = 0.f;
#pragma unroll
                    for (int q = 0; q < 16; ++q) { const f32x4 w4 = *(const LAS f32x4*)(w3l + cc * 68 + 4 * q); a += (h2[4 * q] * w4[0] + h2[4 * q + 1] * w4[1]) + (h2[4 * q + 2] * w4[2] + h2[4 * q + 3] * w4[3]); }
                    const float delta = fabsf(-3.0701134573253944f + (float)ch * ((-15.350567286626973f + 3.0701134573253944f) / 511.0f));
                    const float val = a * fexp(-t * delta);
                    if (smp) {
                        bf16* GRB = (bf16*)(ws + WS_FT_S) + (size_t)ch * 8192;
                        if (half == 0) GRB[LS - l] = (bf16)f2bf(val); else GRB[l == 0 ? 0 : LS + l] = (bf16)(l == 0 ? 0u : f2bf(val));
                    } else ((float*)(ws + WS_FT_P))[(size_t)col * LP + l] = val;
                    const float sa = wave_sum(fabsf(val));
                    if (lane == 0) FP[col * (smp ? 64 : 4) + (smp ? lb : lb - 64)] = sa;
                }
                LDS_WAIT(); asm volatile("" ::: "memory");
            }
        }
    }
    SEAM(1);

    if (IN(2)) {
        FRESH();
        asm volatile("; ==== PHASE 2 ====");
        pg8::Gemm g{HB, (const bf16*)(ws + WS_WIN_T), MT, WINP, DM}; pg8::StaticOrder S; S.init(MT, WINP, G, bx);
        EpiWin E{(bf16*)(ws + WS_P), (float*)(ws + WS_ZS)};
        pg8::gemm_phase<EpiWin, pg8::StaticOrder, PG8_ALIGN, PG8_SP2>(lds, g, S, E, tid);
    }
    SEAM(2);

    if (IN(3)) {
        FRESH();
        asm volatile("; ==== PHASE 3 ====");
        const bf16* P = (const bf16*)(ws + WS_P);
        for (int it = bx; it < MT / 64; it += G) {
            const int m0 = it * 64; const bool smp = m0 >= NP; const int L = smp ? LS : LP; const int l0 = smp ? (m0 - NP) % LS : m0 % LP;
            const int seq = smp ? (m0 - NP) / LS : m0 / LP;
            const int c = tid;
            const float* cw = args.in[I_CONVW]; const float* cb = args.in[I_CONVB];
            float w[3][3], bb[3];
#pragma unroll
            for (int s = 0; s < 3; ++s) { bb[s] = cb[s * 512 + c];
#pragma unroll
                for (int k = 0; k < 3; ++k) w[s][k] = cw[k * 1536 + s * 512 + c]; }
            float prev[3], cur[3];
#pragma unroll
            for (int s = 0; s < 3; ++s) { prev[s] = (l0 > 0) ? bf2f(P[(size_t)(m0 - 1) * 1536 + s * 512 + c]) : 0.f; cur[s] = bf2f(P[(size_t)m0 * 1536 + s * 512 + c]); }
            LAS bf16* ut = (LAS bf16*)lds;
            bf16* X0 = (bf16*)(ws + WS_X0);
            for (int i0 = 0; i0 < 64; i0 += 8) {
                float nx[8][3];
#pragma unroll
                for (int i = 0; i < 8; ++i) { const bool has_next = (l0 + i0 + i + 1) < L;
#pragma unroll
                    for (int s = 0; s < 3; ++s) { const float v = bf2f(P[(size_t)(m0 + i0 + i + (has_next ? 1 : 0)) * 1536 + s * 512 + c]); nx[i][s] = has_next ? v : 0.f; } }
#pragma unroll
                for (int i = 0; i < 8; ++i) {
                    float y[3];
#pragma unroll
                    for (int s = 0; s < 3; ++s) y[s] = prev[s] * w[s][0] + cur[s] * w[s][1] + nx[i][s] * w[s][2] + bb[s];
                    X0[(size_t)(m0 + i0 + i) * 512 + c] = (bf16)f2bf(y[0]);
                    ut[c * 68 + i0 + i] = (bf16)f2bf(y[2] * y[1]);
#pragma unroll
                    for (int s = 0; s < 3; ++s) { prev[s] = cur[s]; cur[s] = nx[i][s]; }
                }
            }
            __syncthreads();
            bf16* UT = (bf16*)(ws + (smp ? WS_UT_S : WS_UT_P)) + (size_t)seq * 512 * L + l0;
            for (int q = tid; q < 512 * 16; q += 512) { const int ch = q >> 4, part = q & 15; const v2u v = *(const LAS v2u*)(ut + ch * 68 + part * 4); *(v2u*)(UT + (size_t)ch * L + part * 4) = v; }
            __syncthreads();
        }
        const float* ZS = (const float*)(ws + WS_ZS);
        bf16* QN = (bf16*)(ws + WS_QN); bf16* KVN = (bf16*)(ws + WS_KVN);
        for (int m = gw; m < MKV; m += NGW) {
            if (m < MT) {
                const bool smp = m >= NP; const int b = smp ? (m - NP) / LS : m / LP, key = smp ? (m - NP) % LS : m % LP;
                const f32x4 a0 = ((const f32x4*)(ZS + (size_t)m * 512))[2 * lane], a1 = ((const f32x4*)(ZS + (size_t)m * 512))[2 * lane + 1];
                float x[8] = {a0[0], a0[1], a0[2], a0[3], a1[0], a1[1], a1[2], a1[3]};
                float ss = 0.f;
                if (lane < 48) {
#pragma unroll
                    for (int i = 0; i < 8; ++i) ss += x[i] * x[i]; }
#pragma unroll
                for (int o = 1; o < 32; o <<= 1) ss += __shfl_xor(ss, o);
                if (lane < 32) {
                    const float r = __builtin_amdgcn_rsqf(ss * (1.f / QL) + RMS_EPS); const float* g = args.in[I_QNORM] + 8 * lane;
                    v4u w; w.x = pk2(x[0] * r * g[0], x[1] * r * g[1]); w.y = pk2(x[2] * r * g[2], x[3] * r * g[3]); w.z = pk2(x[4] * r * g[4], x[5] * r * g[5]); w.w = pk2(x[6] * r * g[6], x[7] * r * g[7]);
                    *(v4u*)(QN + (size_t)m * 256 + 8 * lane) = w;
                } else if (lane < 48) {
                    const int c0 = 8 * (lane - 32); const float r = __builtin_amdgcn_rsqf(ss * (1.f / KVL) + RMS_EPS); const float* g = args.in[I_KVNORM] + c0;
                    float y[8];
#pragma unroll
                    for (int i = 0; i < 8; ++i) y[i] = x[i] * r * g[i];
                    v4u w; w.x = pk2(y[0], y[1]); w.y = pk2(y[2], y[3]); w.z = pk2(y[4], y[5]); w.w = pk2(y[6], y[7]);
                    *(v4u*)(KVN + (size_t)m * 256 + c0) = w;
                    if (!smp) { float* o = args.out + OUT_CKV + (size_t)m * KVL + c0; *(f32x4*)o = (f32x4){y[0], y[1], y[2], y[3]}; *(f32x4*)(o + 4) = (f32x4){y[4], y[5], y[6], y[7]}; }
                }
                {
                    float y[8];
                    const int q = lane - 48; const int seg = (q >> 2) & 1; const bool second = (q & 2) != 0; const int j0 = 8 * (q & 1);
                    const float pf = (float)(seg == 0 ? (key >> 6) : (key & 63));
#pragma unroll
                    for (int i = 0; i < 8; ++i) { const float pr = __shfl_xor(x[i], 2);
                        if (smp) { const float inv = __builtin_amdgcn_exp2f(-(float)(j0 + i) * (13.287712379549449f / 16.0f)); const float rev = pf * inv * INV_2PI;
                            y[i] = x[i] * fcos_rev(rev) + (second ? pr : -pr) * fsin_rev(rev); }
                        else y[i] = x[i]; }
                    if (lane >= 48 && lane < 56) {
                        const int kk = 8 * q;
                        if (!smp) { float* o = args.out + OUT_CKR + (size_t)m * DROPE + kk; *(f32x4*)o = (f32x4){y[0], y[1], y[2], y[3]}; *(f32x4*)(o + 4) = (f32x4){y[4], y[5], y[6], y[7]}; }
                        v4u w; w.x = pk2(y[0], y[1]); w.y = pk2(y[2], y[3]); w.z = pk2(y[4], y[5]); w.w = pk2(y[6], y[7]);
                        bf16* kf = (bf16*)(ws + (smp ? WS_KF_S : WS_KF_P)); const int lk = smp ? LKS : LP;
#pragma unroll
                        for (int h = 0; h < NH; ++h) *(v4u*)(kf + ((size_t)(b * NH + h) * lk + key) * DQK + DNOPE + kk) = w;
                    }
                }
            } else {
                const int mm = m - MT, b = mm / PAST, j = mm % PAST;
                if (lane < 16) { const float* s = args.in[I_CKV] + (size_t)mm * KVL + 8 * lane;
                    v4u w; w.x = pk2(s[0], s[1]); w.y = pk2(s[2], s[3]); w.z = pk2(s[4], s[5]); w.w = pk2(s[6], s[7]); *(v4u*)(KVN + (size_t)m * 256 + 8 * lane) = w; }
                else if (lane < 24) { const int kk = 8 * (lane - 16); const float* s = args.in[I_CKR] + (size_t)mm * DROPE + kk;
                    v4u w; w.x = pk2(s[0], s[1]); w.y = pk2(s[2], s[3]); w.z = pk2(s[4], s[5]); w.w = pk2(s[6], s[7]);
                    bf16* kf = (bf16*)(ws + WS_KF_S);
#pragma unroll
                    for (int h = 0; h < NH; ++h) *(v4u*)(kf + ((size_t)(b * NH + h) * LKS + LS + j) * DQK + DNOPE + kk) = w; }
            }
        }
    }
    SEAM(3);

    if (IN(4)) {
        FRESH();
        asm volatile("; ==== PHASE 4 ====");
        int k256 = 256; asm volatile("" : "+s"(k256));
        { pg8::Gemm g{(const bf16*)(ws + WS_QN), (const bf16*)(ws + WS_QUP_T), MT, 768, k256}; pg8::StaticOrder S; S.init(MT, 768, G, bx);
          EpiStore E{(bf16*)(ws + WS_Q), 768};
          pg8::gemm_phase<EpiStore, pg8::StaticOrder, PG8_ALIGN, PG8_SP2>(lds, g, S, E, tid); }
        { int bx2 = (bx + 144) % G; asm volatile("" : "+s"(bx2)); const int lane2 = fresh_lane(); const int tid = wave * 64 + lane2;
          pg8::Gemm g{(const bf16*)(ws + WS_KVN), (const bf16*)(ws + WS_KVUP_T), MKV, 1024, k256}; pg8::StaticOrder S; S.init(MKV, 1024, G, bx2);
          EpiKV E{(bf16*)(ws + WS_KF_S), (bf16*)(ws + WS_KF_P), (bf16*)(ws + WS_V_S), (bf16*)(ws + WS_V_P)};
          pg8::gemm_phase<EpiKV, pg8::StaticOrder, PG8_ALIGN, PG8_SP2>(lds, g, S, E, tid); }
        { int bx3 = (bx + 88) % G; asm volatile("" : "+s"(bx3)); const int lane3 = fresh_lane(); const int tid = wave * 64 + lane3;
          pg8::Gemm g{(const bf16*)(ws + WS_W1T), (const bf16*)(ws + WS_CBD), DM, 2048, DM}; pg8::StaticOrder S; S.init(DM, 2048, G, bx3);
          EpiStore E{(bf16*)(ws + WS_WFOLD_T), 2048};
          pg8::gemm_phase<EpiStore, pg8::StaticOrder, PG8_ALIGN, PG8_SP2>(lds, g, S, E, tid); }
    }
    SEAM(4);

    if (IN(5)) {
        FRESH();
        asm volatile("; ==== PHASE 5 ====");
        constexpr int NA_S = 2 * BS * NH * (LS / 256), NC_S = HY / 4, NA_P = BP * NH, NC_P = HY, NW_T = (WI_ALL - WI_L0) / 8, NITEM = NA_S + NC_S + NA_P + NC_P + NW_T;
        bf16* YM = HB;
        for (;;) {
            if (tid == 0) MISC[0] = __hip_atomic_fetch_add((unsigned*)(ctl + CW_Q + 64 * args.li), 1u, RLX_AGENT);
            __syncthreads();
            const int it = __builtin_amdgcn_readfirstlane((int)MISC[0]);
            __syncthreads();
            if (it >= NITEM) break;
            const int lane = fresh_lane(); const int tid = wave * 64 + lane;
            const bool isA_S = it < NA_S, isA_P = (it >= NA_S + NC_S) && (it < NA_S + NC_S + NA_P);
            if (isA_S || isA_P) { if (!NO_ATT) {
                int b, h, row0, lk, pos0, koff = 0, nkeys; const bf16 *kf, *vv; float* part = nullptr; unsigned* cnt = nullptr;
                if (isA_S) { const int un = it >> 1, half = it & 1; b = un / (NH * 16); h = (un / 16) % NH; const int qb = un % 16; row0 = NP + b * LS + qb * 256; lk = LKS; pos0 = qb * 256; kf = (const bf16*)(ws + WS_KF_S); vv = (const bf16*)(ws + WS_V_S);
                    nkeys = LKS / 2; koff = half * (LKS / 2); part = (float*)(ws + WS_APART) + (size_t)un * APART_F; cnt = (unsigned*)(ctl + CW_ATT + args.li * 8192 + un * 64); }
                else { const int u = it - NA_S - NC_S; b = u / NH; h = u % NH; row0 = b * LP; lk = LP; pos0 = -1; kf = (const bf16*)(ws + WS_KF_P); vv = (const bf16*)(ws + WS_V_P); nkeys = LP; }
                att::attn_dense_body((const bf16*)(ws + WS_Q) + (size_t)row0 * 768 + h * DQK, kf + ((size_t)(b * NH + h) * lk + koff) * DQK, vv + ((size_t)(b * NH + h) * lk + koff) * DVH,
                                     YM + (size_t)row0 * DM + HY + h * DVH, nkeys, pos0, (LAS char*)lds, tid, part, cnt, MISC); }
            } else if (it < NA_S + NC_S) {
                hconv::item((const bf16*)(ws + WS_FT_S), (const bf16*)(ws + WS_UT_S), (const float*)(ws + WS_FPART_S), args.in[I_HFSKIP], (const bf16*)(ws + WS_X0), YM, (it - NA_S) * 4, lds, tid, lane, wave);
            } else if (it >= NA_S + NC_S + NA_P + NC_P) {
                LAS float* scr = (LAS float*)(lds + wave * 16384);
                weight_item(args, ws, scr, WI_L0 + (it - (NA_S + NC_S + NA_P + NC_P)) * 8 + wave, lane);
                __syncthreads();
            } else if (!NO_CONV) {
                const bool smp = it < NA_S + NC_S; const int ch = smp ? it - NA_S : it - NA_S - NC_S - NA_P;
                const int L = smp ? LS : LP, nb = smp ? BS : BP, tokbase = smp ? NP : 0;
                const float* FT = (const float*)(ws + (smp ? WS_FT_S : WS_FT_P)); const float* FP = (const float*)(ws + (smp ? WS_FPART_S : WS_FPART_P));
                const bf16* UT = (const bf16*)(ws + (smp ? WS_UT_S : WS_UT_P));
                LAS float* Gs = (LAS float*)lds;
                LAS float* Us = (LAS float*)(lds + 40960);
                LAS float* red = (LAS float*)(lds + 40960 + 65536);
                const float* hf = FT + (size_t)ch * L; const float* hb = FT + (size_t)(512 + ch) * L;
                for (int e = tid; e < 2 * L - 1; e += 512) { const int d = e - (L - 1); Gs[e + (e >> 4)] = d >= 0 ? hf[d] : hb[-d]; }
                for (int i = tid; i < nb * L; i += 512) { const int b = i / L, l = i % L; Us[i] = bf2f(UT[((size_t)b * 512 + ch) * L + l]); }
                { const int np = smp ? 64 : 4; float s = 0.f; if (tid < 2 * np) s = FP[(tid < np ? ch : 512 + ch) * np + (tid % np)];
                  s = wave_sum(s); if (lane == 0) red[wave] = s; }
                __syncthreads();
                const float inv_norm = 1.f / ((red[0] + red[1]) + (red[2] + red[3]));
                const int tps = L / 16;
                if (tid < nb * tps) {
                    const int b = tid / tps, t0 = (tid % tps) * 16;
                    float y[16];
#pragma unroll
                    for (int i = 0; i < 16; ++i) y[i] = 0.f;
                    const LAS float* ub = Us + b * L;
                    for (int s0 = 0; s0 < L; s0 += 16) {
                        const int base0 = t0 + L - 1 - s0;
                        float W[31];
#pragma unroll
                        for (int j = 0; j < 31; ++j) { const int e = base0 - 15 + j; W[j] = Gs[e + (e >> 4)]; }
#pragma unroll
                        for (int k = 0; k < 16; ++k) { const float uu = ub[s0 + k];
#pragma unroll
                            for (int i = 0; i < 16; ++i) y[i] += W[15 - k + i] * uu; }
                    }
                    const float skip = args.in[I_HFSKIP][ch];
                    const bf16* X0 = (const bf16*)(ws + WS_X0);
#pragma unroll
                    for (int i = 0; i < 16; ++i) { const size_t row = (size_t)tokbase + (size_t)b * L + t0 + i;
                        const float v = y[i] * inv_norm + skip * ub[t0 + i];
                        YM[row * DM + ch] = (bf16)f2bf(v * bf2f(X0[row * 512 + ch])); }
                }
                __syncthreads();
            }
        }
    }
    SEAM(5);

    if (IN(6)) {
        FRESH();
        asm volatile("; ==== PHASE 6 ====");
        pg8::Gemm g{HB, (const bf16*)(ws + WS_WOUT0_T), MT, DM, DM}; pg8::StaticOrder S; S.init(MT, DM, G, bx);
        EpiRes E{args.in[I_XP], args.in[I_XS], MODS + 2 * 1024, T};
        pg8::gemm_phase<EpiRes, pg8::StaticOrder, PG8_ALIGN, PG8_SP2>(lds, g, S, E, tid);
    }
    SEAM(6);

    if (IN(7)) {
        FRESH();
        asm volatile("; ==== PHASE 7 ====");
        for (int m = gw; m < MT; m += NGW) {
            const float* md = MODS + (size_t)req_of_row(m) * 6144;
            f32x4 v[4]; load_row(T + (size_t)m * DM, lane, v); ln_affine(v, args.in[I_LN1G0], args.in[I_LN1B0], lane); store_row(X + (size_t)m * DM, lane, v);
            adaln_store(v, md + 3 * 1024, md + 4 * 1024, HB + (size_t)m * DM, lane);
        }
    }
    SEAM(7);

    if (IN(8)) {
        FRESH();
        asm volatile("; ==== PHASE 8 ====");
        pg8::Gemm g{HB, (const bf16*)(ws + WS_W1_0), MT, FF, DM}; pg8::StaticOrder S; S.init(MT, FF, G, bx);
        EpiUp E{(bf16*)(ws + WS_HID)};
        pg8::gemm_phase<EpiUp, pg8::StaticOrder, PG8_ALIGN, PG8_SP2>(lds, g, S, E, tid);
    }
    SEAM(8);

    if (IN(9)) {
        FRESH();
        asm volatile("; ==== PHASE 9 ====");
        pg8::Gemm g{(const bf16*)(ws + WS_HID), (const bf16*)(ws + WS_W2_0), MT, DM, FF}; pg8::StaticOrder S; S.init(MT, DM, G, bx);
        EpiRes E{X, X + (size_t)NP * DM, MODS + 5 * 1024, T};
        pg8::gemm_phase<EpiRes, pg8::StaticOrder, PG8_ALIGN, PG8_SP2>(lds, g, S, E, tid);
    }
    SEAM(9);

    if (IN(10)) {
        FRESH();
        asm volatile("; ==== PHASE 10 ====");
        const float* MODS1 = MODS + 3 * 6144;
        for (int it = bx; it < MT / 32; it += G) {
            const int m0 = it * 32; const bool smp = m0 >= NP; const int L = smp ? LS : LP; const int l0 = smp ? (m0 - NP) % LS : m0 % LP; const int seq = smp ? (m0 - NP) / LS : m0 / LP;
            LAS bf16* ht = (LAS bf16*)lds;
            const float* md = MODS1 + (size_t)req_of_row(m0) * 6144;
            for (int rr = 0; rr < 4; ++rr) { const int i = wave * 4 + rr, m = m0 + i;
                f32x4 v[4]; load_row(T + (size_t)m * DM, lane, v); ln_affine(v, args.in[I_LN2G0], args.in[I_LN2B0], lane); store_row(X + (size_t)m * DM, lane, v);
                float mean, rstd; row_stats(v, mean, rstd);
#pragma unroll
                for (int j = 0; j < 4; ++j) { const int c = 4 * lane + 256 * j; const f32x4 sc = *(const f32x4*)(md + 1024 + c), sh = *(const f32x4*)(md + c);
                    const f32x4 h = (v[j] - mean) * rstd * (sc + 1.0f) + sh;
#pragma unroll
                    for (int e = 0; e < 4; ++e) ht[(c + e) * 40 + i] = (bf16)f2bf(h[e]); }
            }
            __syncthreads();
            bf16* HT = HB + (smp ? (size_t)NP * DM + (size_t)seq * DM * LS : (size_t)seq * DM * LP) + l0;
            for (int q = tid; q < 1024 * 4; q += 512) { const int c = q >> 2, part = q & 3; const v4u v = *(const LAS v4u*)(ht + c * 40 + part * 8); *(v4u*)(HT + (size_t)c * L + part * 8) = v; }
            __syncthreads();
        }
        for (size_t i = gt; i < (size_t)LS * LS / 8; i += NGT) {
            const int rho = (int)(i >> 9), l8 = (int)(i & 511) * 8; const int k = rho > 2048 ? rho - 2048 : rho; unsigned w[4];
#pragma unroll
            for (int e = 0; e < 8; e += 2) { const float r0 = (float)((k * (l8 + e)) & 4095) * (1.f / 4096.f), r1 = (float)((k * (l8 + e + 1)) & 4095) * (1.f / 4096.f);
                const float a = (rho > 2048 ? __builtin_amdgcn_sinf(r0) : __builtin_amdgcn_cosf(r0)) * 0.015625f, b = (rho > 2048 ? __builtin_amdgcn_sinf(r1) : __builtin_amdgcn_cosf(r1)) * 0.015625f;
                w[e >> 1] = pk2(a, b); }
            ((v4u*)(ws + WS_D4096))[i] = (v4u){w[0], w[1], w[2], w[3]};
        }
    }
    SEAM(10);

    if (IN(11)) {
        FRESH();
        asm volatile("; ==== PHASE 11 ====");
        { pg8::Gemm g{(const bf16*)(ws + WS_D4096), HB + (size_t)NP * DM, LS, BS * DM, LS}; pg8::StaticOrder S; S.init(LS, BS * DM, G, bx);
          EpiDft E{(bf16*)(ws + WS_UV), LS, NP};
          pg8::gemm_phase<EpiDft, pg8::StaticOrder, PG8_ALIGN, PG8_SP2>(lds, g, S, E, tid); }
        { int bx2 = (bx + 128) % G; asm volatile("" : "+s"(bx2)); const int lane2 = fresh_lane(); const int tid = wave * 64 + lane2;
          pg8::Gemm g{(const bf16*)(ws + WS_D256), HB, LP, BP * DM, LP}; pg8::StaticOrder S; S.init(LP, BP * DM, G, bx2);
          EpiDft E{(bf16*)(ws + WS_UV), LP, 0};
          pg8::gemm_phase<EpiDft, pg8::StaticOrder, PG8_ALIGN, PG8_SP2>(lds, g, S, E, tid); }
    }
    SEAM(11);

    if (IN(12)) {
        FRESH();
        asm volatile("; ==== PHASE 12 ====");
        pg8::Gemm g{(const bf16*)(ws + WS_UV), (const bf16*)(ws + WS_WFOLD_T), MT, DM, 2048}; pg8::StaticOrder S; S.init(MT, DM, G, bx);
        EpiRes E{X, X + (size_t)NP * DM, MODS + 3 * 6144 + 2 * 1024, T};
        pg8::gemm_phase<EpiRes, pg8::StaticOrder, PG8_ALIGN, PG8_SP2>(lds, g, S, E, tid);
    }
    SEAM(12);

    if (IN(13)) {
        FRESH();
        asm volatile("; ==== PHASE 13 ====");
        for (int m = gw; m < MT; m += NGW) {
            const float* md = MODS + 3 * 6144 + (size_t)req_of_row(m) * 6144;
            f32x4 v[4]; load_row(T + (size_t)m * DM, lane, v); ln_affine(v, args.in[I_LN1G1], args.in[I_LN1B1], lane); store_row(X + (size_t)m * DM, lane, v);
            adaln_store(v, md + 3 * 1024, md + 4 * 1024, HB + (size_t)m * DM, lane);
        }
    }
    SEAM(13);

    if (IN(14)) {
        FRESH();
        asm volatile("; ==== PHASE 14 ====");
        pg8::Gemm g{HB, (const bf16*)(ws + WS_W1_1), MT, FF, DM}; pg8::StaticOrder S; S.init(MT, FF, G, bx);
        EpiUp E{(bf16*)(ws + WS_HID)};
        pg8::gemm_phase<EpiUp, pg8::StaticOrder, PG8_ALIGN, PG8_SP2>(lds, g, S, E, tid);
    }
    SEAM(14);

    if (IN(15)) {
        FRESH();
        asm volatile("; ==== PHASE 15 ====");
        pg8::Gemm g{(const bf16*)(ws + WS_HID), (const bf16*)(ws + WS_W2_1), MT, DM, FF}; pg8::StaticOrder S; S.init(MT, DM, G, bx);
        EpiRes E{X, X + (size_t)NP * DM, MODS + 3 * 6144 + 5 * 1024, T};
        pg8::gemm_phase<EpiRes, pg8::StaticOrder, PG8_ALIGN, PG8_SP2>(lds, g, S, E, tid);
    }
    SEAM(15);

    if (IN(16)) {
        FRESH();
        asm volatile("; ==== PHASE 16 ====");
        for (int m = gw; m < MT; m += NGW) {
            f32x4 v[4]; load_row(T + (size_t)m * DM, lane, v); ln_affine(v, args.in[I_LN2G1], args.in[I_LN2B1], lane); store_row(X + (size_t)m * DM, lane, v);
        }
    }
#undef IN
#undef SEAM
}

extern "C" void kernel_launch(void* const* d_in, const int* in_sizes, int n_in, void* d_out, int out_size, void* d_ws, size_t ws_size, hipStream_t stream) {
    static int grid = 0;
    if (grid == 0) {
        if (n_in != 38 || ws_size < WS_END) { fprintf(stderr, "kernel_launch: expected 38 inputs and >= %zu bytes of workspace; got %d, %zu\n", (size_t)WS_END, n_in, ws_size); grid = -1; return; }
        int dev = 0, cus = 0;
        if (hipGetDevice(&dev) != hipSuccess || hipDeviceGetAttribute(&cus, hipDeviceAttributeMultiprocessorCount, dev) != hipSuccess) { grid = -1; return; }
        if (hipFuncSetAttribute((const void*)fwd_kernel, hipFuncAttributeMaxDynamicSharedMemorySize, LDS_BYTES) != hipSuccess) { fprintf(stderr, "kernel_launch: hipFuncSetAttribute failed\n"); grid = -1; return; }
        int per_cu = 0;
        if (hipOccupancyMaxActiveBlocksPerMultiprocessor(&per_cu, (const void*)fwd_kernel, 512, LDS_BYTES) != hipSuccess || per_cu < 1) fprintf(stderr, "kernel_launch: occupancy query reports %d\n", per_cu);
        (void)hipGetLastError();
        grid = cus;
    }
    if (grid < 0) return;
    (void)hipMemsetAsync((char*)d_ws + WS_CTL, 0, CTL_ZERO_BYTES, stream);
    Args a{};
    for (int i = 0; i < 38; ++i) a.in[i] = (const float*)d_in[i];
    a.out = (float*)d_out; a.ws = (unsigned char*)d_ws;
#if MK_PER_PHASE
    for (int p = 0; p < NPHASE; ++p) { a.ph_lo = p; a.ph_hi = p + 1; a.li = 0; hipLaunchKernelGGL(fwd_kernel, dim3(grid), dim3(512), LDS_BYTES, stream, a); }
#elif defined(PROBE_A)
    a.ph_lo = 0; a.ph_hi = PROBE_B; a.li = 0; hipLaunchKernelGGL(fwd_kernel, dim3(grid), dim3(512), LDS_BYTES, stream, a);
    a.ph_lo = PROBE_A; a.ph_hi = NPHASE; a.li = 1; hipLaunchKernelGGL(fwd_kernel, dim3(grid), dim3(512), LDS_BYTES, stream, a);
#else
    a.ph_lo = 0; a.ph_hi = NPHASE; a.li = 0;
    hipLaunchKernelGGL(fwd_kernel, dim3(grid), dim3(512), LDS_BYTES, stream, a);
#endif
    const hipError_t le = hipPeekAtLastError();
    if (le != hipSuccess) fprintf(stderr, "kernel_launch: launch failed: %s\n", hipGetErrorName(le));
}
```

Measured before the change: 1.239 ms.

## Add stream-K split-K scheduling for DFT GEMM, rebalance conv items, tweak attention partial stores

Adds a SplitOrder scheduler that divides the K-loop of the large DFT GEMM in phase 11 across workgroups. Partial accumulators go to fp32 slabs, and the finishing workgroup spins on a counter before adding the slab in its epilogue. This is meant to cut tail imbalance when the tile count does not divide evenly over the CUs. Separately, the prompt-side Hyena convolution items now process two channels per item with vectorized loads and prefetched gate values. The attention partial-result stores are reworked to use dwordx4 stores. A probe mask for phase-5 item classes is also added, which brings spin-wait and slab traffic risk.

```diff
diff --git a/kernel.hip b/kernel.hip
--- a/kernel.hip
+++ b/kernel.hip
@@ -15,7 +15,7 @@
 __host__ __device__ __forceinline__ void stage_rc(int b, int& R, int& C) { const int st = b / 1024, sb = b % 1024, swz = sb ^ (((sb >> 9) & 1) << 5); R = (st >> 1) * 16 + swz / 64; C = (st & 1) * 32 + (swz % 64) / 2; }
 __host__ __device__ __forceinline__ int perm32(int rho) { const int n = rho >> 4, i = rho & 15; return 8 * (i >> 2) + 4 * n + (i & 3); }
 
-struct Unit { int pm, pn; };
+struct Unit { int pm, pn; int k0, nt, mode, slab, need, tile; };
 struct Gemm { const bf16_t* A; const bf16_t* Bt; int M, N, K; };
 
 struct StaticOrder {
@@ -25,12 +25,38 @@
         const long L = (long)i * G + c; if (L >= nwg) return false;
         int wgid = (int)L; { const int q = nwg / NXCD, r = nwg % NXCD, xcd = wgid % NXCD, off = wgid / NXCD; wgid = (xcd < r ? xcd * (q + 1) : r * (q + 1) + (xcd - r) * q) + off; }
         const int nig = WGM * nN, gid = wgid / nig, fm = gid * WGM, gsz = (nM - fm) < WGM ? (nM - fm) : WGM;
-        u.pm = fm + ((wgid % nig) % gsz); u.pn = (wgid % nig) / gsz; return true;
-    }
+        u.pm = fm + ((wgid % nig) % gsz); u.pn = (wgid % nig) / gsz; u.k0 = 0; u.nt = 0; u.mode = 0; u.slab = 0; u.need = 0; u.tile = 0; return true;
+    }
+    static constexpr bool SPLIT = false;
     __device__ __forceinline__ void a_ready(const Unit&) const {}
     __device__ __forceinline__ void done(const Unit&) const {}
 };
 
+struct SplitOrder {
+    static constexpr bool SPLIT = true;
+    int nM, nN, NT, per, c, lo, hi, tf, ns, give_last, P; float* slabs; unsigned* cnt;
+    __device__ __forceinline__ void init(int M, int N, int K, int G_, int c_, float* slabs_, unsigned* cnt_) {
+        nM = M / BM; nN = N / BM; NT = K / BK; c = c_; slabs = slabs_; cnt = cnt_;
+        const int TU = nM * nN * NT; per = (TU + G_ - 1) / G_; per += per & 1;
+        lo = c * per; hi = lo + per < TU ? lo + per : TU; if (lo >= TU) { lo = 0; hi = 0; }
+        tf = lo / NT; ns = hi > lo ? (hi - 1) / NT - tf + 1 : 0; give_last = (hi % NT) != 0 ? 1 : 0;
+        int a = per, b = NT; while (b) { const int t = a % b; a = b; b = t; } P = NT / a;
+    }
+    __device__ __forceinline__ int giver_index(int j) const { return j - j / P; }
+    __device__ __forceinline__ bool next(int i, Unit& u) const {
+        if (i >= ns) return false;
+        int sidx; if (ns == 1) sidx = 0; else if (give_last && i == 0) sidx = ns - 1; else if (i == ns - 1) sidx = 0; else sidx = i - give_last + 1;
+        const int T = tf + sidx, tlo = T * NT, thi = tlo + NT; const int a = lo > tlo ? lo : tlo, b = hi < thi ? hi : thi;
+        const int nig = WGM * nN, gid = T / nig, fm = gid * WGM, gsz = (nM - fm) < WGM ? (nM - fm) : WGM;
+        u.pm = fm + ((T % nig) % gsz); u.pn = (T % nig) / gsz; u.k0 = a - tlo; u.nt = b - a; u.tile = T;
+        if (b != thi) { u.mode = 1; u.slab = giver_index(c); u.need = 0; }
+        else if (a != tlo) { const int c0 = tlo / per; u.mode = 2; u.slab = giver_index(c0); u.need = c - c0; }
+        else { u.mode = 0; u.slab = 0; u.need = 0; }
+        return true;
+    }
+    __device__ __forceinline__ void a_ready(const Unit&) const {}
+    __device__ __forceinline__ void done(const Unit&) const {}
+};
 __device__ __forceinline__ unsigned cvt_pk_bf16(float lo, float hi) { unsigned r; asm volatile("v_cvt_pk_bf16_f32 %0, %1, %2" : "=v"(r) : "v"(lo), "v"(hi)); return r; }
 template <class Epi, class Sched, bool ALIGN_EPI = false, bool SP2 = false>
 __device__ __forceinline__ void gemm_phase(PG8_LAS unsigned char* lds, const Gemm g, const Sched& S, const Epi& E, const int tid) {
@@ -69,7 +95,7 @@
 #pragma unroll
                 for (int n = 0; n < 2; ++n) acc[a][b][m][n] = (f32x4){0.f, 0.f, 0.f, 0.f};
     bf16x8 At[4][2], B0[2][2], B1[2][2];
-    const char* cA = (const char*)g.A + (size_t)cur.pm * tstep; const char* cB = (const char*)g.Bt + (size_t)cur.pn * tstep;
+    const char* cA = (const char*)g.A + (size_t)cur.pm * tstep + (size_t)cur.k0 * kstep; const char* cB = (const char*)g.Bt + (size_t)cur.pn * tstep + (size_t)cur.k0 * kstep;
     S.a_ready(cur);
     if constexpr (SP2) {
         PG8_STAGE(PG8_SB(0, 0), cB, voffB); PG8_STAGE(PG8_SB(0, 1), cB + hstep, voffB); PG8_STAGE(PG8_SA(0, 0), cA, voffA); PG8_STAGE(PG8_SA(0, 1), cA + hstep, voffA);
@@ -86,9 +112,10 @@
     }
     for (;;) {
         const bool has_next = S.next(ui + 1, nxt);
-        const char* nA = has_next ? (const char*)g.A + (size_t)nxt.pm * tstep : cA; const char* nB = has_next ? (const char*)g.Bt + (size_t)nxt.pn * tstep : cB;
-        for (int t = 0; t < nt; t += 2) {
-            const bool last = (t == nt - 2);
+        const char* nA = has_next ? (const char*)g.A + (size_t)nxt.pm * tstep + (size_t)nxt.k0 * kstep : cA; const char* nB = has_next ? (const char*)g.Bt + (size_t)nxt.pn * tstep + (size_t)nxt.k0 * kstep : cB;
+        const int ntc = cur.nt ? cur.nt : nt;
+        for (int t = 0; t < ntc; t += 2) {
+            const bool last = (t == ntc - 2);
             const char* a1 = cA + (size_t)(t + 1) * kstep;
             const char* a2 = last ? nA : cA + (size_t)(t + 2) * kstep; const char* b2 = last ? nB : cB + (size_t)(t + 2) * kstep;
             const char* a3 = a2 + kstep; const char* b3 = b2 + kstep;
@@ -122,7 +149,32 @@
             }
         }
         if constexpr (ALIGN_EPI) { if (wr == 0) PG8_BAR; }
-        if constexpr (!Epi::AFTER_DRAIN) { E(acc, cur, wr, wc, fr, fq); S.done(cur); }
+        if constexpr (!Epi::AFTER_DRAIN) {
+            Unit eu = cur; eu.pm = __builtin_amdgcn_readfirstlane(cur.pm); eu.pn = __builtin_amdgcn_readfirstlane(cur.pn); eu.slab = __builtin_amdgcn_readfirstlane(cur.slab); eu.tile = __builtin_amdgcn_readfirstlane(cur.tile);
+            eu.need = __builtin_amdgcn_readfirstlane(cur.need); eu.mode = __builtin_amdgcn_readfirstlane(cur.mode);
+            asm volatile("" : "+s"(eu.pm), "+s"(eu.pn), "+s"(eu.slab), "+s"(eu.tile), "+s"(eu.need), "+s"(eu.mode));
+            if constexpr (Sched::SPLIT) {
+                if (eu.mode == 1) {
+                    const float* sp = S.slabs + (size_t)eu.slab * 65536 + wid * 8192 + lane * 4;
+#pragma unroll
+                    for (int a = 0; a < 2; ++a)
+#pragma unroll
+                        for (int b = 0; b < 2; ++b)
+#pragma unroll
+                            for (int m = 0; m < 4; ++m)
+#pragma unroll
+                                for (int n = 0; n < 2; ++n) { const f32x4 v = acc[a][b][m][n]; const float* p = sp + (((a * 2 + b) * 4 + m) * 2 + n) * 256;
+                                    asm volatile("global_store_dwordx4 %0, %1, off sc1\n\ts_nop 1" :: "v"(p), "v"(v) : "memory"); }
+                    asm volatile("s_waitcnt vmcnt(0)" ::: "memory");
+                    if (lane == 0) __hip_atomic_fetch_add(S.cnt + eu.tile * 32, 1u, __ATOMIC_RELAXED, __HIP_MEMORY_SCOPE_AGENT);
+                } else if (eu.mode == 2) {
+                    unsigned sp_ = 0;
+                    while ((unsigned)__builtin_amdgcn_readfirstlane(__hip_atomic_load(S.cnt + eu.tile * 32, __ATOMIC_RELAXED, __HIP_MEMORY_SCOPE_AGENT)) < 8u) { __builtin_amdgcn_s_sleep(8); if (++sp_ > (1u << 20)) break; }
+                    __builtin_amdgcn_fence(__ATOMIC_ACQUIRE, "agent");
+                    E.template run<true>(acc, eu, wr, wc, fr, fq, S.slabs + (size_t)eu.slab * 65536 + wid * 8192 + lane * 4);
+                } else E.template run<false>(acc, eu, wr, wc, fr, fq, nullptr);
+            } else E.template run<false>(acc, eu, wr, wc, fr, fq, nullptr);
+            S.done(cur); }
         if (!has_next) break;
 #pragma unroll
         for (int a = 0; a < 2; ++a)
@@ -192,7 +244,7 @@
 constexpr size_t WS_P = 152 * MiB, WS_ZS = 188 * MiB, WS_QN = 212 * MiB, WS_KVN = 218 * MiB, WS_Q = 225 * MiB, WS_X0 = 243 * MiB;
 constexpr size_t WS_HID = 152 * MiB, WS_UV = 152 * MiB;
 constexpr size_t WS_END = 256 * MiB;
-constexpr int CW_TMO = 0, CW_Q = 64, CW_BAR = 4096, CW_ATT = 16384;
+constexpr int CW_TMO = 0, CW_Q = 64, CW_BAR = 4096, CW_ATT = 16384, CW_SPLIT = 32768;
 constexpr size_t WS_APART = 152 * MiB; constexpr int APART_F = 8 * 4 * 16 * 64 + 8 * 128;
 
 constexpr int RING_BYTES = 131072, LDSCTL_OFF = 160 * 1024 - 512, MISC_OFF = LDSCTL_OFF + 320, LDS_BYTES = 160 * 1024;
@@ -282,7 +334,7 @@
     __syncthreads();
 }
 
-struct Args { const float* in[38]; float* out; unsigned char* ws; int ph_lo, ph_hi, li, pad; };
+struct Args { const float* in[38]; float* out; unsigned char* ws; int ph_lo, ph_hi, li, mask; };
 enum { I_XP = 0, I_XS, I_CKV, I_CKR, I_C, I_CCTX, I_ADA0_W, I_ADA0_B, I_WIN, I_CONVW, I_CONVB, I_HFW1, I_HFB1, I_HFFREQ, I_HFW2, I_HFB2, I_HFW3, I_HFSKIP,
        I_QNORM, I_QUP, I_KVNORM, I_KVUP, I_WOUT0, I_LN1G0, I_LN1B0, I_W1_0, I_W2_0, I_LN2G0, I_LN2B0, I_ADA1_W, I_ADA1_B, I_WOUT1, I_LN1G1, I_LN1B1, I_W1_1, I_W2_1, I_LN2G1, I_LN2B1 };
 constexpr size_t OUT_CKV = (size_t)MT * DM, OUT_CKR = OUT_CKV + (size_t)NP * KVL;
@@ -293,25 +345,26 @@
 typedef unsigned u32x4 __attribute__((ext_vector_type(4)));
 __device__ __forceinline__ u32x4 pack8(const f32x4& a, const f32x4& b) { u32x4 w; w.x = cvt_pk_bf16(a[0], a[1]); w.y = cvt_pk_bf16(a[2], a[3]); w.z = cvt_pk_bf16(b[0], b[1]); w.w = cvt_pk_bf16(b[2], b[3]); return w; }
 
+#define SLAB_ADD(v, ai, bj, m, n) do { if constexpr (SL) (v) += *(const f32x4*)(slab + ((((ai) * 2 + (bj)) * 4 + (m)) * 2 + (n)) * 256); } while (0)
 struct EpiWin {
     static constexpr bool PERM = true, AFTER_DRAIN = false;
     bf16* P; float* ZS;
-    __device__ __forceinline__ void operator()(const f32x4 (&acc)[2][2][4][2], const Unit& u, int wr, int wc, int fr, int fq) const {
+    template <bool SL> __device__ __forceinline__ void run(const f32x4 (&acc)[2][2][4][2], const Unit& u, int wr, int wc, int fr, int fq, const float* slab) const {
         const int row0 = u.pm * BM + wr * 64 + fr, colt = u.pn * BM + wc * 32 + 8 * fq;
 #pragma unroll
         for (int ai = 0; ai < 2; ++ai)
 #pragma unroll
             for (int m = 0; m < 4; ++m) { const int row = row0 + ai * HALF + m * 16;
 #pragma unroll
-                for (int bj = 0; bj < 2; ++bj) { const int col = colt + bj * HALF;
-                    if (u.pn < 6) *(u32x4*)(P + (size_t)row * 1536 + col) = pack8(acc[ai][bj][m][0], acc[ai][bj][m][1]);
-                    else { float* d = ZS + (size_t)row * 512 + (col - 1536); *(f32x4*)d = acc[ai][bj][m][0]; *(f32x4*)(d + 4) = acc[ai][bj][m][1]; } } }
+                for (int bj = 0; bj < 2; ++bj) { const int col = colt + bj * HALF; f32x4 a0 = acc[ai][bj][m][0], a1 = acc[ai][bj][m][1]; SLAB_ADD(a0, ai, bj, m, 0); SLAB_ADD(a1, ai, bj, m, 1);
+                    if (u.pn < 6) *(u32x4*)(P + (size_t)row * 1536 + col) = pack8(a0, a1);
+                    else { float* d = ZS + (size_t)row * 512 + (col - 1536); *(f32x4*)d = a0; *(f32x4*)(d + 4) = a1; } } }
     }
 };
 struct EpiStore {
     static constexpr bool PERM = true, AFTER_DRAIN = false;
     bf16* O; int ld;
-    __device__ __forceinline__ void operator()(const f32x4 (&acc)[2][2][4][2], const Unit& u, int wr, int wc, int fr, int fq) const {
+    template <bool SL> __device__ __forceinline__ void run(const f32x4 (&acc)[2][2][4][2], const Unit& u, int wr, int wc, int fr, int fq, const float* slab) const {
         const int row0 = u.pm * BM + wr * 64 + fr, colt = u.pn * BM + wc * 32 + 8 * fq;
 #pragma unroll
         for (int ai = 0; ai < 2; ++ai)
@@ -324,7 +377,7 @@
 struct EpiKV {
     static constexpr bool PERM = true, AFTER_DRAIN = false;
     bf16 *KFs, *KFp, *Vs, *Vp;
-    __device__ __forceinline__ void operator()(const f32x4 (&acc)[2][2][4][2], const Unit& u, int wr, int wc, int fr, int fq) const {
+    template <bool SL> __device__ __forceinline__ void run(const f32x4 (&acc)[2][2][4][2], const Unit& u, int wr, int wc, int fr, int fq, const float* slab) const {
         const int m0 = u.pm * BM; bf16* kf; bf16* vv; int lk, key0, b;
         if (m0 < NP) { b = m0 / LP; key0 = 0; lk = LP; kf = KFp; vv = Vp; }
         else if (m0 < MT) { b = (m0 - NP) / LS; key0 = (m0 - NP) % LS; lk = LKS; kf = KFs; vv = Vs; }
@@ -343,7 +396,7 @@
     static constexpr bool PERM = false, AFTER_DRAIN = false;
     const float* xp; const float* xs; const float* gate;
     float* T;
-    __device__ __forceinline__ void operator()(const f32x4 (&acc)[2][2][4][2], const Unit& u, int wr, int wc, int fr, int fq) const {
+    template <bool SL> __device__ __forceinline__ void run(const f32x4 (&acc)[2][2][4][2], const Unit& u, int wr, int wc, int fr, int fq, const float* slab) const {
         const int m0 = u.pm * BM, row0 = m0 + wr * 64 + fr, col0 = u.pn * BM + wc * 32 + 4 * fq;
         const float* g = gate + (size_t)req_of_row(m0) * 6144;
         f32x4 gv[2][2];
@@ -359,14 +412,14 @@
 #pragma unroll
                 for (int bj = 0; bj < 2; ++bj)
 #pragma unroll
-                    for (int n = 0; n < 2; ++n) { const int col = col0 + bj * HALF + n * 16; const f32x4 xv = *(const f32x4*)(xr + col);
-                        *(f32x4*)(T + (size_t)row * DM + col) = xv * ALPHA + gv[bj][n] * acc[ai][bj][m][n]; } }
+                    for (int n = 0; n < 2; ++n) { const int col = col0 + bj * HALF + n * 16; const f32x4 xv = *(const f32x4*)(xr + col); f32x4 a = acc[ai][bj][m][n]; SLAB_ADD(a, ai, bj, m, n);
+                        *(f32x4*)(T + (size_t)row * DM + col) = xv * ALPHA + gv[bj][n] * a; } }
     }
 };
 struct EpiUp {
     static constexpr bool PERM = true, AFTER_DRAIN = false;
     bf16* H;
-    __device__ __forceinline__ void operator()(const f32x4 (&acc)[2][2][4][2], const Unit& u, int wr, int wc, int fr, int fq) const {
+    template <bool SL> __device__ __forceinline__ void run(const f32x4 (&acc)[2][2][4][2], const Unit& u, int wr, int wc, int fr, int fq, const float* slab) const {
         const int row0 = u.pm * BM + wr * 64 + fr, colt = u.pn * BM + wc * 32 + 8 * fq;
 #pragma unroll
         for (int ai = 0; ai < 2; ++ai)
@@ -382,20 +435,21 @@
 struct EpiDft {
     static constexpr bool PERM = true, AFTER_DRAIN = false;
     bf16* UV; int L, tokbase;
-    __device__ __forceinline__ void operator()(const f32x4 (&acc)[2][2][4][2], const Unit& u, int wr, int wc, int fr, int fq) const {
-        const int rho0 = u.pm * BM + wr * 64 + fr, n0 = u.pn * BM + wc * 32 + 8 * fq, hl = L >> 1;
+    template <bool SL> __device__ __forceinline__ void run(const f32x4 (&acc)[2][2][4][2], const Unit& u, int wr, int wc, int fr, int fq, const float* slab) const {
+        int rl = wr * 64 + fr, cl = wc * 32 + 8 * fq; asm volatile("" : "+v"(rl), "+v"(cl));
+        const int rho0 = u.pm * BM + rl, n0 = u.pn * BM + cl, hl = L >> 1;
 #pragma unroll
         for (int ai = 0; ai < 2; ++ai)
 #pragma unroll
             for (int m = 0; m < 4; ++m) { const int rho = rho0 + ai * HALF + m * 16; const int part = rho > hl ? 1 : 0; const int k = part ? rho - hl : rho;
 #pragma unroll
                 for (int bj = 0; bj < 2; ++bj) { const int n = n0 + bj * HALF, b = n >> 10, c = n & 1023;
-                    const f32x4 a0 = acc[ai][bj][m][0], a1 = acc[ai][bj][m][1];
+                    f32x4 a0 = acc[ai][bj][m][0], a1 = acc[ai][bj][m][1]; SLAB_ADD(a0, ai, bj, m, 0); SLAB_ADD(a1, ai, bj, m, 1);
                     bf16* r1 = UV + (size_t)(tokbase + b * L + k) * 2048 + part * 1024 + c;
                     *(u32x4*)r1 = pack8(a0, a1);
                     if (k != 0 && k != hl) { bf16* r2 = UV + (size_t)(tokbase + b * L + (L - k)) * 2048 + part * 1024 + c;
                         *(u32x4*)r2 = part ? pack8(-a0, -a1) : pack8(a0, a1); }
-                    else if (part == 0) *(u32x4*)(r1 + 1024) = (u32x4){0u, 0u, 0u, 0u}; } }
+                    else if (part == 0) { unsigned zz = 0u; asm volatile("" : "+v"(zz)); *(u32x4*)(r1 + 1024) = (u32x4){zz, zz, zz, zz}; } } }
     }
 };
 
@@ -545,15 +599,16 @@
     if (tid == 0) misc[1] = __hip_atomic_fetch_add(cnt, 1u, __ATOMIC_RELAXED, __HIP_MEMORY_SCOPE_AGENT);
     __syncthreads();
     const unsigned ticket = misc[1];
-    float* po = part + (size_t)wid * (4 * 16 * 64) + lane; float* pml = part + 8 * 4 * 16 * 64 + wid * 128 + lane;
+    float* po = part + (size_t)wid * (4 * 16 * 64) + lane * 4; float* pml = part + 8 * 4 * 16 * 64 + wid * 128 + lane;
     if (ticket == 0u) {
 #pragma unroll
       for (int d0 = 0; d0 < 4; ++d0)
 #pragma unroll
-        for (int r = 0; r < 16; ++r) po[(d0 * 16 + r) * 64] = o[d0][r];
-      pml[0] = m_reg; pml[64] = l_reg;
+        for (int r4 = 0; r4 < 4; ++r4) { const f32x4 v = {o[d0][4 * r4], o[d0][4 * r4 + 1], o[d0][4 * r4 + 2], o[d0][4 * r4 + 3]}; const float* p = po + (d0 * 4 + r4) * 256;
+          asm volatile("global_store_dwordx4 %0, %1, off sc1\n\ts_nop 1" :: "v"(p), "v"(v) : "memory"); }
+      __hip_atomic_store((unsigned*)pml, __float_as_uint(m_reg), __ATOMIC_RELAXED, __HIP_MEMORY_SCOPE_AGENT); __hip_atomic_store((unsigned*)pml + 64, __float_as_uint(l_reg), __ATOMIC_RELAXED, __HIP_MEMORY_SCOPE_AGENT);
       asm volatile("s_waitcnt vmcnt(0)" ::: "memory"); __syncthreads();
-      if (tid == 0) { __builtin_amdgcn_fence(__ATOMIC_RELEASE, "agent"); asm volatile("s_waitcnt vmcnt(0)" ::: "memory"); __hip_atomic_store(cnt + 1, 1u, __ATOMIC_RELAXED, __HIP_MEMORY_SCOPE_AGENT); }
+      if (tid == 0) __hip_atomic_store(cnt + 1, 1u, __ATOMIC_RELAXED, __HIP_MEMORY_SCOPE_AGENT);
       write_out = false;
     } else {
       if (tid == 0) { unsigned sp = 0; while (__hip_atomic_load(cnt + 1, __ATOMIC_RELAXED, __HIP_MEMORY_SCOPE_AGENT) == 0u) { __builtin_amdgcn_s_sleep(2); if (++sp > (1u << 22)) break; }
@@ -564,9 +619,11 @@
       const float f1 = __builtin_amdgcn_exp2f((m_reg - mn) * C), f2 = __builtin_amdgcn_exp2f((m2 - mn) * C); const float il = __builtin_amdgcn_rcpf(l_reg * f1 + l2 * f2);
       if (hi == 0) { li_l[r32] = f1 * il; al_l[r32] = f2 * il; } asm volatile("s_waitcnt lgkmcnt(0)" ::: "memory");
 #pragma unroll
-      for (int r = 0; r < 16; ++r) { const float ga = li_l[crow(r, hi)], gb = al_l[crow(r, hi)];
-#pragma unroll
-        for (int d0 = 0; d0 < 4; ++d0) o[d0][r] = o[d0][r] * ga + po[(d0 * 16 + r) * 64] * gb; }
+      for (int r4 = 0; r4 < 4; ++r4)
+#pragma unroll
+        for (int d0 = 0; d0 < 4; ++d0) { const f32x4 pv = *(const f32x4*)(po + (d0 * 4 + r4) * 256);
+#pragma unroll
+          for (int e = 0; e < 4; ++e) { const int r = 4 * r4 + e; o[d0][r] = o[d0][r] * li_l[crow(r, hi)] + pv[e] * al_l[crow(r, hi)]; } }
       g1 = 0.f;
     }
   }
@@ -663,6 +720,7 @@
     if (tid < 32) { const int ch = tid >> 3, b = (tid >> 2) & 1, j = tid & 3; const v4u z = {0u, 0u, 0u, 0u};
         *(LAS v4u*)(lds + ch * SLOT + 16384 + b * UB + (j < 2 ? 16 * j : 32 + 8192 + 16 * (j - 2))) = z; }
     __syncthreads();
+    v2u x0v[16];
     {
         const int slot = wave & 3, khalf = wave >> 2;
         const LAS unsigned char* gr = lds + slot * SLOT; const LAS unsigned char* ubuf = gr + 16384;
@@ -679,15 +737,39 @@
 #pragma unroll
             for (int g = 0; g < 16; ++g) acc[Q][g] = khalf ? 0.f : skn * bf2f(ul[16 * (32 * Q + crow(g, h)) + c]);
         int nks = khalf ? 128 : 129; asm volatile("" : "+s"(nks));
-        for (int ks = 0; ks < nks; ++ks) {
-            const LAS unsigned* bq = (const LAS unsigned*)bp;
-            const unsigned d0 = bq[0], d1 = bq[1], d2 = bq[2], d3 = bq[3], d4 = bq[4];
-            u32x4 bw; bw.x = __builtin_amdgcn_alignbit(d1, d0, sh); bw.y = __builtin_amdgcn_alignbit(d2, d1, sh); bw.z = __builtin_amdgcn_alignbit(d3, d2, sh); bw.w = __builtin_amdgcn_alignbit(d4, d3, sh);
-            const bf16x8 bf = __builtin_bit_cast(bf16x8, bw);
-#pragma unroll
-            for (int Q = 0; Q < 8; ++Q) { const bf16x8 af = *(const LAS bf16x8*)(ap + 1024 * (7 - Q)); acc[Q] = __builtin_amdgcn_mfma_f32_32x32x16_bf16(af, bf, acc[Q], 0, 0, 0); }
-            ap += 32; bp += 32;
-        }
+        unsigned aa = (unsigned)(uintptr_t)ap, ba = (unsigned)(uintptr_t)bp;
+        bf16x8 fa0, fa1, fa2, fa3, fa4, fa5, fa6, fa7, fb0, fb1, fb2, fb3, fb4, fb5, fb6, fb7; v2u da01, da23, db01, db23; unsigned da4, db4;
+#define HC_LD(F0, F1, F2, F3, F4, F5, F6, F7, D01, D23, D4) do { \
+            asm volatile("ds_read_b128 %0, %1 offset:7168" : "=v"(F0) : "v"(aa)); asm volatile("ds_read_b128 %0, %1 offset:6144" : "=v"(F1) : "v"(aa)); \
+            asm volatile("ds_read2_b32 %0, %1 offset1:1" : "=v"(D01) : "v"(ba)); asm volatile("ds_read2_b32 %0, %1 offset0:2 offset1:3" : "=v"(D23) : "v"(ba)); asm volatile("ds_read_b32 %0, %1 offset:16" : "=v"(D4) : "v"(ba)); \
+            asm volatile("ds_read_b128 %0, %1 offset:5120" : "=v"(F2) : "v"(aa)); asm volatile("ds_read_b128 %0, %1 offset:4096" : "=v"(F3) : "v"(aa)); \
+            asm volatile("ds_read_b128 %0, %1 offset:3072" : "=v"(F4) : "v"(aa)); asm volatile("ds_read_b128 %0, %1 offset:2048" : "=v"(F5) : "v"(aa)); \
+            asm volatile("ds_read_b128 %0, %1 offset:1024" : "=v"(F6) : "v"(aa)); asm volatile("ds_read_b128 %0, %1" : "=v"(F7) : "v"(aa)); __builtin_amdgcn_sched_barrier(0); } while (0)
+#define HC_WAIT(F0, F1, F2, F3, F4, F5, F6, F7, D01, D23, D4) do { __builtin_amdgcn_sched_barrier(0); asm volatile("s_waitcnt lgkmcnt(0)" : "+v"(F0), "+v"(F1), "+v"(F2), "+v"(F3), "+v"(F4), "+v"(F5), "+v"(F6), "+v"(F7), "+v"(D01), "+v"(D23), "+v"(D4)); \
+            __builtin_amdgcn_sched_barrier(0); } while (0)
+#define HC_MMA(F0, F1, F2, F3, F4, F5, F6, F7, D01, D23, D4) do { u32x4 bw; bw.x = __builtin_amdgcn_alignbit(D01.y, D01.x, sh); bw.y = __builtin_amdgcn_alignbit(D23.x, D01.y, sh); bw.z = __builtin_amdgcn_alignbit(D23.y, D23.x, sh); \
+            bw.w = __builtin_amdgcn_alignbit(D4, D23.y, sh); const bf16x8 bf = __builtin_bit_cast(bf16x8, bw); \
+            acc[0] = __builtin_amdgcn_mfma_f32_32x32x16_bf16(F0, bf, acc[0], 0, 0, 0); acc[1] = __builtin_amdgcn_mfma_f32_32x32x16_bf16(F1, bf, acc[1], 0, 0, 0); \
+            acc[2] = __builtin_amdgcn_mfma_f32_32x32x16_bf16(F2, bf, acc[2], 0, 0, 0); acc[3] = __builtin_amdgcn_mfma_f32_32x32x16_bf16(F3, bf, acc[3], 0, 0, 0); \
+            acc[4] = __builtin_amdgcn_mfma_f32_32x32x16_bf16(F4, bf, acc[4], 0, 0, 0); acc[5] = __builtin_amdgcn_mfma_f32_32x32x16_bf16(F5, bf, acc[5], 0, 0, 0); \
+            acc[6] = __builtin_amdgcn_mfma_f32_32x32x16_bf16(F6, bf, acc[6], 0, 0, 0); acc[7] = __builtin_amdgcn_mfma_f32_32x32x16_bf16(F7, bf, acc[7], 0, 0, 0); } while (0)
+        HC_LD(fa0, fa1, fa2, fa3, fa4, fa5, fa6, fa7, da01, da23, da4);
+        int npair = nks >> 1;
+        for (int kp = 0; kp < npair; ++kp) {
+            HC_WAIT(fa0, fa1, fa2, fa3, fa4, fa5, fa6, fa7, da01, da23, da4);
+            aa += 32; ba += 32; HC_LD(fb0, fb1, fb2, fb3, fb4, fb5, fb6, fb7, db01, db23, db4);
+            HC_MMA(fa0, fa1, fa2, fa3, fa4, fa5, fa6, fa7, da01, da23, da4);
+            HC_WAIT(fb0, fb1, fb2, fb3, fb4, fb5, fb6, fb7, db01, db23, db4);
+            aa += 32; ba += 32; HC_LD(fa0, fa1, fa2, fa3, fa4, fa5, fa6, fa7, da01, da23, da4);
+            HC_MMA(fb0, fb1, fb2, fb3, fb4, fb5, fb6, fb7, db01, db23, db4);
+        }
+        HC_WAIT(fa0, fa1, fa2, fa3, fa4, fa5, fa6, fa7, da01, da23, da4);
+        if (nks & 1) HC_MMA(fa0, fa1, fa2, fa3, fa4, fa5, fa6, fa7, da01, da23, da4);
+#undef HC_LD
+#undef HC_WAIT
+#undef HC_MMA
+#pragma unroll
+        for (int i = 0; i < 16; ++i) { const int q = tid + 512 * i; x0v[i] = *(const v2u*)(X0 + ((size_t)NP + q) * HY + ch0); }
         asm volatile("s_waitcnt lgkmcnt(0)" ::: "memory");
         __syncthreads();
         LAS f32x4* xch = (LAS f32x4*)(lds + slot * SLOT);
@@ -715,8 +797,8 @@
         }
     }
     __syncthreads();
-    for (int q = tid; q < 2 * LS; q += 512) { const int b = q >> 12, t = q & (LS - 1); const size_t row = (size_t)NP + (size_t)b * LS + t;
-        const v2u xv = *(const v2u*)(X0 + row * HY + ch0);
+#pragma unroll
+    for (int i = 0; i < 16; ++i) { const int q = tid + 512 * i; const size_t row = (size_t)NP + q; const v2u xv = x0v[i];
         const float y0 = bf2f(*(const LAS bf16*)(lds + 0 * SLOT + 2 * q)), y1 = bf2f(*(const LAS bf16*)(lds + 1 * SLOT + 2 * q)), y2 = bf2f(*(const LAS bf16*)(lds + 2 * SLOT + 2 * q)), y3 = bf2f(*(const LAS bf16*)(lds + 3 * SLOT + 2 * q));
         v2u o; o.x = pk2(y0 * bf2f((unsigned short)(xv.x & 0xffffu)), y1 * bf2f((unsigned short)(xv.x >> 16))); o.y = pk2(y2 * bf2f((unsigned short)(xv.y & 0xffffu)), y3 * bf2f((unsigned short)(xv.y >> 16)));
         *(v2u*)(YM + row * DM + ch0) = o; }
@@ -754,6 +836,8 @@
 #define PHASE_MASK 0x1FFFF
 #endif
 #define IN(k) ((((PHASE_MASK) >> (k)) & 1) && lo <= (k) && (k) < hi)
+#define SPLIT_CNT(b) ((unsigned*)(ctl + CW_SPLIT + (args.li * 6 + (b)) * 16384))
+#define SLABS(mib) ((float*)(ws + (size_t)(mib) * MiB))
 #define SEAM(k) do { if (IN(k) && IN((k) + 1)) xcd_barrier(bar); } while (0)
 
     if (IN(0)) {
@@ -841,6 +925,8 @@
                 LDS_WAIT(); asm volatile("" ::: "memory");
                 const float t = (float)l / (float)(L - 1);
                 float* FP = (float*)(ws + (smp ? WS_FPART_S : WS_FPART_P));
+                float av[32];
+#pragma unroll
                 for (int cc = 0; cc < 32; ++cc) {
                     const int col = cg * 32 + cc, ch = col & 511, half = col >> 9;
                     float a = 0.f;
@@ -852,9 +938,16 @@
                         bf16* GRB = (bf16*)(ws + WS_FT_S) + (size_t)ch * 8192;
                         if (half == 0) GRB[LS - l] = (bf16)f2bf(val); else GRB[l == 0 ? 0 : LS + l] = (bf16)(l == 0 ? 0u : f2bf(val));
                     } else ((float*)(ws + WS_FT_P))[(size_t)col * LP + l] = val;
-                    const float sa = wave_sum(fabsf(val));
-                    if (lane == 0) FP[col * (smp ? 64 : 4) + (smp ? lb : lb - 64)] = sa;
+                    av[cc] = fabsf(val);
                 }
+#pragma unroll
+                for (int o = 1; o < 64; o <<= 1) {
+#pragma unroll
+                    for (int cc = 0; cc < 32; ++cc) av[cc] += __shfl_xor(av[cc], o); }
+                if (lane < 32) { float sel = av[0];
+#pragma unroll
+                    for (int cc = 1; cc < 32; ++cc) sel = (lane == cc) ? av[cc] : sel;
+                    FP[(cg * 32 + lane) * (smp ? 64 : 4) + (smp ? lb : lb - 64)] = sel; }
                 LDS_WAIT(); asm volatile("" ::: "memory");
             }
         }
@@ -990,7 +1083,7 @@
     if (IN(5)) {
         FRESH();
         asm volatile("; ==== PHASE 5 ====");
-        constexpr int NA_S = 2 * BS * NH * (LS / 256), NC_S = HY / 4, NA_P = BP * NH, NC_P = HY, NW_T = (WI_ALL - WI_L0) / 8, NITEM = NA_S + NC_S + NA_P + NC_P + NW_T;
+        constexpr int NA_S = 2 * BS * NH * (LS / 256), NC_S = HY / 4, NA_P = BP * NH, NC_P = HY / 2, NW_T = (WI_ALL - WI_L0) / 8, NITEM = NA_S + NC_S + NA_P + NC_P + NW_T;
         bf16* YM = HB;
         for (;;) {
             if (tid == 0) MISC[0] = __hip_atomic_fetch_add((unsigned*)(ctl + CW_Q + 64 * args.li), 1u, RLX_AGENT);
@@ -998,6 +1091,7 @@
             const int it = __builtin_amdgcn_readfirstlane((int)MISC[0]);
             __syncthreads();
             if (it >= NITEM) break;
+            { const int cls = it < NA_S ? 0 : it < NA_S + NC_S ? 1 : it < NA_S + NC_S + NA_P ? 2 : it < NA_S + NC_S + NA_P + NC_P ? 3 : 4; if (!((args.mask >> cls) & 1)) continue; }
             const int lane = fresh_lane(); const int tid = wave * 64 + lane;
             const bool isA_S = it < NA_S, isA_P = (it >= NA_S + NC_S) && (it < NA_S + NC_S + NA_P);
             if (isA_S || isA_P) { if (!NO_ATT) {
@@ -1014,43 +1108,43 @@
                 weight_item(args, ws, scr, WI_L0 + (it - (NA_S + NC_S + NA_P + NC_P)) * 8 + wave, lane);
                 __syncthreads();
             } else if (!NO_CONV) {
-                const bool smp = it < NA_S + NC_S; const int ch = smp ? it - NA_S : it - NA_S - NC_S - NA_P;
-                const int L = smp ? LS : LP, nb = smp ? BS : BP, tokbase = smp ? NP : 0;
-                const float* FT = (const float*)(ws + (smp ? WS_FT_S : WS_FT_P)); const float* FP = (const float*)(ws + (smp ? WS_FPART_S : WS_FPART_P));
-                const bf16* UT = (const bf16*)(ws + (smp ? WS_UT_S : WS_UT_P));
+                const int ch0 = (it - NA_S - NC_S - NA_P) * 2;
+                const float* FT = (const float*)(ws + WS_FT_P); const float* FP = (const float*)(ws + WS_FPART_P);
+                const bf16* UT = (const bf16*)(ws + WS_UT_P);
                 LAS float* Gs = (LAS float*)lds;
-                LAS float* Us = (LAS float*)(lds + 40960);
-                LAS float* red = (LAS float*)(lds + 40960 + 65536);
-                const float* hf = FT + (size_t)ch * L; const float* hb = FT + (size_t)(512 + ch) * L;
-                for (int e = tid; e < 2 * L - 1; e += 512) { const int d = e - (L - 1); Gs[e + (e >> 4)] = d >= 0 ? hf[d] : hb[-d]; }
-                for (int i = tid; i < nb * L; i += 512) { const int b = i / L, l = i % L; Us[i] = bf2f(UT[((size_t)b * 512 + ch) * L + l]); }
-                { const int np = smp ? 64 : 4; float s = 0.f; if (tid < 2 * np) s = FP[(tid < np ? ch : 512 + ch) * np + (tid % np)];
-                  s = wave_sum(s); if (lane == 0) red[wave] = s; }
+                LAS float* Us = (LAS float*)(lds + 8192);
+                for (int q = tid; q < 2 * 512; q += 512) { const int cl = q >> 9, e = q & 511; if (e < 2 * LP - 1) { const int d = e - (LP - 1); const int ch = ch0 + cl;
+                    Gs[cl * 576 + e + (e >> 4)] = d >= 0 ? FT[(size_t)ch * LP + d] : FT[(size_t)(512 + ch) * LP - d]; } }
+                for (int q = tid; q < 2 * BP * LP / 8; q += 512) { const int cl = q >> 9, b = (q >> 5) & 15, l8 = (q & 31) * 8; const v4u v = *(const v4u*)(UT + ((size_t)b * 512 + ch0 + cl) * LP + l8);
+                    LAS float* d = Us + (cl * BP + b) * LP + l8; d[0] = bf2f((unsigned short)(v.x & 0xffffu)); d[1] = bf2f((unsigned short)(v.x >> 16)); d[2] = bf2f((unsigned short)(v.y & 0xffffu)); d[3] = bf2f((unsigned short)(v.y >> 16));
+                    d[4] = bf2f((unsigned short)(v.z & 0xffffu)); d[5] = bf2f((unsigned short)(v.z >> 16)); d[6] = bf2f((unsigned short)(v.w & 0xffffu)); d[7] = bf2f((unsigned short)(v.w >> 16)); }
+                const int cl = tid >> 8, ch = ch0 + cl, b = (tid >> 4) & 15, t0 = (tid & 15) * 16;
+                const float nsum = ((FP[ch * 4] + FP[ch * 4 + 1]) + (FP[ch * 4 + 2] + FP[ch * 4 + 3])) + ((FP[(512 + ch) * 4] + FP[(512 + ch) * 4 + 1]) + (FP[(512 + ch) * 4 + 2] + FP[(512 + ch) * 4 + 3]));
+                const float inv_norm = 1.f / nsum, skip = args.in[I_HFSKIP][ch];
+                const bf16* X0 = (const bf16*)(ws + WS_X0);
+                float x0v[16];
+#pragma unroll
+                for (int i = 0; i < 16; ++i) x0v[i] = bf2f(X0[((size_t)b * LP + t0 + i) * 512 + ch]);
                 __syncthreads();
-                const float inv_norm = 1.f / ((red[0] + red[1]) + (red[2] + red[3]));
-                const int tps = L / 16;
-                if (tid < nb * tps) {
-                    const int b = tid / tps, t0 = (tid % tps) * 16;
+                {
                     float y[16];
 #pragma unroll
                     for (int i = 0; i < 16; ++i) y[i] = 0.f;
-                    const LAS float* ub = Us + b * L;
-                    for (int s0 = 0; s0 < L; s0 += 16) {
-                        const int base0 = t0 + L - 1 - s0;
+                    const LAS float* ub = Us + (cl * BP + b) * LP; const LAS float* gs = Gs + cl * 576;
+                    for (int s0 = 0; s0 < LP; s0 += 16) {
+                        const int base0 = t0 + LP - 1 - s0;
                         float W[31];
 #pragma unroll
-                        for (int j = 0; j < 31; ++j) { const int e = base0 - 15 + j; W[j] = Gs[e + (e >> 4)]; }
+                        for (int j = 0; j < 31; ++j) { const int e = base0 - 15 + j; W[j] = gs[e + (e >> 4)]; }
 #pragma unroll
                         for (int k = 0; k < 16; ++k) { const float uu = ub[s0 + k];
 #pragma unroll
                             for (int i = 0; i < 16; ++i) y[i] += W[15 - k + i] * uu; }
                     }
-                    const float skip = args.in[I_HFSKIP][ch];
-                    const bf16* X0 = (const bf16*)(ws + WS_X0);
-#pragma unroll
-                    for (int i = 0; i < 16; ++i) { const size_t row = (size_t)tokbase + (size_t)b * L + t0 + i;
+#pragma unroll
+                    for (int i = 0; i < 16; ++i) { const size_t row = (size_t)b * LP + t0 + i;
                         const float v = y[i] * inv_norm + skip * ub[t0 + i];
-                        YM[row * DM + ch] = (bf16)f2bf(v * bf2f(X0[row * 512 + ch])); }
+                        YM[row * DM + ch] = (bf16)f2bf(v * x0v[i]); }
                 }
                 __syncthreads();
             }
@@ -1132,9 +1226,9 @@
     if (IN(11)) {
         FRESH();
         asm volatile("; ==== PHASE 11 ====");
-        { pg8::Gemm g{(const bf16*)(ws + WS_D4096), HB + (size_t)NP * DM, LS, BS * DM, LS}; pg8::StaticOrder S; S.init(LS, BS * DM, G, bx);
+        { pg8::Gemm g{(const bf16*)(ws + WS_D4096), HB + (size_t)NP * DM, LS, BS * DM, LS}; pg8::SplitOrder S; S.init(LS, BS * DM, LS, G, vcu, SLABS(200), SPLIT_CNT(3));
           EpiDft E{(bf16*)(ws + WS_UV), LS, NP};
-          pg8::gemm_phase<EpiDft, pg8::StaticOrder, PG8_ALIGN, PG8_SP2>(lds, g, S, E, tid); }
+          pg8::gemm_phase<EpiDft, pg8::SplitOrder, PG8_ALIGN, PG8_SP2>(lds, g, S, E, tid); }
         { int bx2 = (bx + 128) % G; asm volatile("" : "+s"(bx2)); const int lane2 = fresh_lane(); const int tid = wave * 64 + lane2;
           pg8::Gemm g{(const bf16*)(ws + WS_D256), HB, LP, BP * DM, LP}; pg8::StaticOrder S; S.init(LP, BP * DM, G, bx2);
           EpiDft E{(bf16*)(ws + WS_UV), LP, 0};
@@ -1209,12 +1303,15 @@
     for (int i = 0; i < 38; ++i) a.in[i] = (const float*)d_in[i];
     a.out = (float*)d_out; a.ws = (unsigned char*)d_ws;
 #if MK_PER_PHASE
-    for (int p = 0; p < NPHASE; ++p) { a.ph_lo = p; a.ph_hi = p + 1; a.li = 0; hipLaunchKernelGGL(fwd_kernel, dim3(grid), dim3(512), LDS_BYTES, stream, a); }
+    for (int p = 0; p < NPHASE; ++p) { a.ph_lo = p; a.ph_hi = p + 1; a.li = 0; a.mask = 31; hipLaunchKernelGGL(fwd_kernel, dim3(grid), dim3(512), LDS_BYTES, stream, a); }
 #elif defined(PROBE_A)
-    a.ph_lo = 0; a.ph_hi = PROBE_B; a.li = 0; hipLaunchKernelGGL(fwd_kernel, dim3(grid), dim3(512), LDS_BYTES, stream, a);
-    a.ph_lo = PROBE_A; a.ph_hi = NPHASE; a.li = 1; hipLaunchKernelGGL(fwd_kernel, dim3(grid), dim3(512), LDS_BYTES, stream, a);
+#ifndef PROBE_MASK5
+#define PROBE_MASK5 31
+#endif
+    a.mask = 31; a.ph_lo = 0; a.ph_hi = PROBE_B; a.li = 0; hipLaunchKernelGGL(fwd_kernel, dim3(grid), dim3(512), LDS_BYTES, stream, a);
+    a.mask = PROBE_MASK5; a.ph_lo = PROBE_A; a.ph_hi = NPHASE; a.li = 1; hipLaunchKernelGGL(fwd_kernel, dim3(grid), dim3(512), LDS_BYTES, stream, a);
 #else
-    a.ph_lo = 0; a.ph_hi = NPHASE; a.li = 0;
+    a.ph_lo = 0; a.ph_hi = NPHASE; a.li = 0; a.mask = 31;
     hipLaunchKernelGGL(fwd_kernel, dim3(grid), dim3(512), LDS_BYTES, stream, a);
 #endif
     const hipError_t le = hipPeekAtLastError();
```

Result: faster. 1.205 ms (-2.8%).
